# Kernel optimization log

Hardware: AMD Instinct MI355X
Metric: run time of the kernel (lower is better)

Reference implementation:

```python
"""Hybrid streaming-encoder residual block (DEPTH layers, pre-RMSNorm, parallel gated branches).

Each layer: h = RMSNorm(x); one combined input projection of h feeds three parallel branches
  A: chunked softmax attention (8 heads x 128) over a 9-chunk key band (own chunk + 8 previous),
     per-head QK-RMSNorm, learned per-head bias indexed by clipped relative distance;
  B: RWKV-7 time mixing (16 heads x 64): token-shift lerp, data-dependent decay, in-context
     learning rate, vector-valued delta-rule state update, per-head GroupNorm and bonus term;
  C: cross-attention (4 heads x 256) into 256 RMS-normalised memory tokens, QK-RMSNorm.
Every branch output is multiplied by a SiLU gate path of its own width (from the combined
projection), projected to D_MODEL, merged with per-channel sigmoid gates computed from h
(one gate per branch), then one output projection and the residual add.

Inputs: x (BATCH, SEQ, D_MODEL), mem (BATCH, N_MEM, D_MODEL), per-layer weights stacked on a
leading DEPTH axis. Output: (BATCH, SEQ, D_MODEL).
"""
import numpy as np
import jax
import jax.numpy as jnp
from jax import lax

D_MODEL = 2048
BATCH = 8
SEQ = 2048
DEPTH = 1

CHUNK = 64
N_MEM = 256
NORM_EPS = 1e-6
NEG_INF = -1e30

A_HEADS = 8
A_HEAD_DIM = 128
A_WIDTH = A_HEADS * A_HEAD_DIM
A_LEFT_CHUNKS = 8
A_BAND = (A_LEFT_CHUNKS + 1) * CHUNK
REL_CLIP = 128

B_HEADS = 16
B_HEAD_DIM = 64
B_WIDTH = B_HEADS * B_HEAD_DIM
DECAY_LORA = 64
ICLR_LORA = 64
GN_EPS = 64e-5

C_HEADS = 4
C_HEAD_DIM = 256
C_WIDTH = C_HEADS * C_HEAD_DIM

IN_SPLITS = (A_WIDTH,) * 4 + (B_WIDTH,) * 4 + (DECAY_LORA, ICLR_LORA) + (C_WIDTH,) * 2 + (D_MODEL,) * 3
IN_COLS = sum(IN_SPLITS)


def rms_norm(x, g):
    xf = x.astype(jnp.float32)
    y = xf * lax.rsqrt(jnp.mean(xf * xf, axis=-1, keepdims=True) + NORM_EPS)
    return (y * g.astype(jnp.float32)).astype(x.dtype)


def _rel_index():
    r = np.arange(CHUNK)[:, None]
    m = np.arange(A_BAND)[None, :]
    dist = r + A_LEFT_CHUNKS * CHUNK - m
    return np.clip(dist, -REL_CLIP, REL_CLIP) + REL_CLIP


def chunked_band_attention(q, k, v, rel_bias):
    bsz, s, h, dh = q.shape
    n_chunks = s // CHUNK
    pad = A_LEFT_CHUNKS * CHUNK
    kp = jnp.pad(k, ((0, 0), (pad, 0), (0, 0), (0, 0)))
    vp = jnp.pad(v, ((0, 0), (pad, 0), (0, 0), (0, 0)))
    bias = rel_bias[:, _rel_index()].astype(jnp.float32)
    band_pos = jnp.arange(A_BAND) - pad
    scale = dh ** -0.5

    def one_chunk(c):
        start = c * CHUNK
        qc = lax.dynamic_slice_in_dim(q, start, CHUNK, axis=1)
        kc = lax.dynamic_slice_in_dim(kp, start, A_BAND, axis=1)
        vc = lax.dynamic_slice_in_dim(vp, start, A_BAND, axis=1)
        sc = jnp.einsum('bqhd,bkhd->bhqk', qc, kc, preferred_element_type=jnp.float32) * scale + bias
        valid = (start + band_pos) >= 0
        sc = jnp.where(valid[None, None, None, :], sc, NEG_INF)
        p = jax.nn.softmax(sc, axis=-1)
        return jnp.einsum('bhqk,bkhd->bqhd', p.astype(vc.dtype), vc)

    out = lax.map(one_chunk, jnp.arange(n_chunks))
    return jnp.transpose(out, (1, 0, 2, 3, 4)).reshape(bsz, s, h * dh)


def token_shift_lerp(p, mu):
    prev = jnp.pad(p, ((0, 0), (1, 0), (0, 0)))[:, :-1]
    return p + mu * (prev - p)


def rwkv7_scan(r, decay, k, v, a_vec, b_vec):
    bsz, _, h, n = r.shape

    def step(state, inp):
        r_t, w_t, k_t, v_t, a_t, b_t = inp
        sa = jnp.einsum('bhij,bhj->bhi', state, a_t)
        state = state * w_t[:, :, None, :] + sa[..., None] * b_t[:, :, None, :] + v_t[..., None] * k_t[:, :, None, :]
        return state, jnp.einsum('bhij,bhj->bhi', state, r_t)

    xs = tuple(jnp.moveaxis(t, 1, 0) for t in (r, decay, k, v, a_vec, b_vec))
    s0 = jnp.zeros((bsz, h, n, n), jnp.float32)
    _, out = lax.scan(step, s0, xs)
    return jnp.moveaxis(out, 0, 1)


def rwkv7_time_mix(p_r, p_k, p_v, p_wd, p_ad, mu_rkv, mu_w, mu_a, w0, w2, a0, a2, k_k, k_a, r_k, ln_w, ln_b):
    f = lambda t: t.astype(jnp.float32)
    p_r, p_k, p_v, p_wd, p_ad = f(p_r), f(p_k), f(p_v), f(p_wd), f(p_ad)
    bsz, s, _ = p_r.shape
    r = token_shift_lerp(p_r, f(mu_rkv[0]))
    k = token_shift_lerp(p_k, f(mu_rkv[1]))
    v = token_shift_lerp(p_v, f(mu_rkv[2]))
    wd = token_shift_lerp(p_wd, f(mu_w))
    ad = token_shift_lerp(p_ad, f(mu_a))
    w = -jax.nn.softplus(-(f(w0) + jnp.tanh(wd) @ f(w2))) - 0.5
    decay = jnp.exp(-jnp.exp(w))
    a = jax.nn.sigmoid(f(a0) + ad @ f(a2))
    heads = lambda t: t.reshape(bsz, s, B_HEADS, B_HEAD_DIM)
    kk = heads(k * f(k_k))
    kk = kk * lax.rsqrt(jnp.maximum(jnp.sum(kk * kk, axis=-1, keepdims=True), 1e-24))
    k = k * (1.0 + (a - 1.0) * f(k_a))
    rh, kh, vh, ah, dh = heads(r), heads(k), heads(v), heads(a), heads(decay)
    o = rwkv7_scan(rh, dh, kh, vh, -kk, kk * ah)
    mean = jnp.mean(o, axis=-1, keepdims=True)
    var = jnp.mean(jnp.square(o - mean), axis=-1, keepdims=True)
    o = ((o - mean) * lax.rsqrt(var + GN_EPS)).reshape(bsz, s, B_WIDTH) * f(ln_w) + f(ln_b)
    bonus = jnp.sum(rh * kh * f(r_k), axis=-1, keepdims=True) * vh
    return o + bonus.reshape(bsz, s, B_WIDTH)


def memory_cross_attention(q, mk, mv):
    bsz, s, h, dh = q.shape
    sc = jnp.einsum('bshd,bmhd->bhsm', q, mk, preferred_element_type=jnp.float32) * (dh ** -0.5)
    p = jax.nn.softmax(sc, axis=-1)
    out = jnp.einsum('bhsm,bmhd->bshd', p.astype(mv.dtype), mv)
    return out.reshape(bsz, s, h * dh)


def hybrid_layer(x, mem, norm_g, w_in, a_q_g, a_k_g, a_rel_bias, w_up_a,
                 b_mu_rkv, b_mu_w, b_mu_a, b_w0, b_w2, b_a0, b_a2, b_k_k, b_k_a, b_r_k,
                 b_ln_w, b_ln_b, w_up_b, mem_norm_g, w_mem_kv, c_q_g, c_k_g, w_up_c, w_o):
    bsz, s, _ = x.shape
    h = rms_norm(x, norm_g)
    proj = h @ w_in
    offsets = np.cumsum(np.array(IN_SPLITS))[:-1].tolist()
    (aq, ak, av, az, br, bk, bv, bz, bwd, bad, cq, cz, ga, gb, gc) = jnp.split(proj, offsets, axis=-1)

    aq = rms_norm(aq.reshape(bsz, s, A_HEADS, A_HEAD_DIM), a_q_g)
    ak = rms_norm(ak.reshape(bsz, s, A_HEADS, A_HEAD_DIM), a_k_g)
    av = av.reshape(bsz, s, A_HEADS, A_HEAD_DIM)
    ya = chunked_band_attention(aq, ak, av, a_rel_bias) * jax.nn.silu(az)

    yb = rwkv7_time_mix(br, bk, bv, bwd, bad, b_mu_rkv, b_mu_w, b_mu_a, b_w0, b_w2, b_a0, b_a2,
                        b_k_k, b_k_a, b_r_k, b_ln_w, b_ln_b).astype(x.dtype) * jax.nn.silu(bz)

    m = rms_norm(mem, mem_norm_g)
    mk, mv = jnp.split(m @ w_mem_kv, 2, axis=-1)
    mk = rms_norm(mk.reshape(bsz, N_MEM, C_HEADS, C_HEAD_DIM), c_k_g)
    mv = mv.reshape(bsz, N_MEM, C_HEADS, C_HEAD_DIM)
    cq = rms_norm(cq.reshape(bsz, s, C_HEADS, C_HEAD_DIM), c_q_g)
    yc = memory_cross_attention(cq, mk, mv) * jax.nn.silu(cz)

    merged = (jax.nn.sigmoid(ga) * (ya @ w_up_a)
              + jax.nn.sigmoid(gb) * (yb @ w_up_b)
              + jax.nn.sigmoid(gc) * (yc @ w_up_c))
    return x + merged @ w_o


def setup_inputs(seed: int = 0) -> dict:
    key = jax.random.key(seed)
    ks = jax.random.split(key, 32)
    nrm = lambda k, shape, sc: jax.random.normal(k, shape, jnp.float32) * sc
    L = DEPTH
    return {
        "x": nrm(ks[0], (BATCH, SEQ, D_MODEL), 1.0),
        "mem": nrm(ks[1], (BATCH, N_MEM, D_MODEL), 1.0),
        "norm_g": 1.0 + nrm(ks[2], (L, D_MODEL), 0.1),
        "w_in": nrm(ks[3], (L, D_MODEL, IN_COLS), D_MODEL ** -0.5),
        "a_q_g": 1.0 + nrm(ks[4], (L, A_HEAD_DIM), 0.1),
        "a_k_g": 1.0 + nrm(ks[5], (L, A_HEAD_DIM), 0.1),
        "a_rel_bias": nrm(ks[6], (L, A_HEADS, 2 * REL_CLIP + 1), 0.5),
        "w_up_a": nrm(ks[7], (L, A_WIDTH, D_MODEL), A_WIDTH ** -0.5),
        "b_mu_rkv": jax.random.uniform(ks[8], (L, 3, B_WIDTH), jnp.float32),
        "b_mu_w": jax.random.uniform(ks[9], (L, DECAY_LORA), jnp.float32),
        "b_mu_a": jax.random.uniform(ks[10], (L, ICLR_LORA), jnp.float32),
        "b_w0": jax.random.uniform(ks[11], (L, B_WIDTH), jnp.float32, minval=-3.0, maxval=0.5),
        "b_w2": nrm(ks[12], (L, DECAY_LORA, B_WIDTH), 0.1),
        "b_a0": nrm(ks[13], (L, B_WIDTH), 0.5),
        "b_a2": nrm(ks[14], (L, ICLR_LORA, B_WIDTH), 0.1),
        "b_k_k": 0.85 + nrm(ks[15], (L, B_WIDTH), 0.05),
        "b_k_a": 1.0 + nrm(ks[16], (L, B_WIDTH), 0.05),
        "b_r_k": nrm(ks[17], (L, B_HEADS, B_HEAD_DIM), 0.1),
        "b_ln_w": 1.0 + nrm(ks[18], (L, B_WIDTH), 0.1),
        "b_ln_b": nrm(ks[19], (L, B_WIDTH), 0.02),
        "w_up_b": nrm(ks[20], (L, B_WIDTH, D_MODEL), B_WIDTH ** -0.5),
        "mem_norm_g": 1.0 + nrm(ks[21], (L, D_MODEL), 0.1),
        "w_mem_kv": nrm(ks[22], (L, D_MODEL, 2 * C_WIDTH), D_MODEL ** -0.5),
        "c_q_g": 1.0 + nrm(ks[23], (L, C_HEAD_DIM), 0.1),
        "c_k_g": 1.0 + nrm(ks[24], (L, C_HEAD_DIM), 0.1),
        "w_up_c": nrm(ks[25], (L, C_WIDTH, D_MODEL), C_WIDTH ** -0.5),
        "w_o": nrm(ks[26], (L, D_MODEL, D_MODEL), D_MODEL ** -0.5),
    }


def reference(x, mem, norm_g, w_in, a_q_g, a_k_g, a_rel_bias, w_up_a,
              b_mu_rkv, b_mu_w, b_mu_a, b_w0, b_w2, b_a0, b_a2, b_k_k, b_k_a, b_r_k,
              b_ln_w, b_ln_b, w_up_b, mem_norm_g, w_mem_kv, c_q_g, c_k_g, w_up_c, w_o):
    for l in range(DEPTH):
        x = hybrid_layer(x, mem, norm_g[l], w_in[l], a_q_g[l], a_k_g[l], a_rel_bias[l], w_up_a[l],
                         b_mu_rkv[l], b_mu_w[l], b_mu_a[l], b_w0[l], b_w2[l], b_a0[l], b_a2[l],
                         b_k_k[l], b_k_a[l], b_r_k[l], b_ln_w[l], b_ln_b[l], w_up_b[l],
                         mem_norm_g[l], w_mem_kv[l], c_q_g[l], c_k_g[l], w_up_c[l], w_o[l])
    return x
```

## Files before the change

kernel.hip:

```cpp
#include <hip/hip_runtime.h>
#include <hip/hip_cooperative_groups.h>
#include <cstdio>
namespace cg = cooperative_groups;

#define DI __device__ __forceinline__
#define LAS __attribute__((address_space(3)))
typedef unsigned short bf16_t;
typedef short bf16x8 __attribute__((ext_vector_type(8)));
typedef float f32x2 __attribute__((ext_vector_type(2)));
typedef float f32x4 __attribute__((ext_vector_type(4)));
typedef float f32x16 __attribute__((ext_vector_type(16)));
typedef unsigned u32x2 __attribute__((ext_vector_type(2)));
typedef unsigned u32x4 __attribute__((ext_vector_type(4)));
typedef __bf16 bf16v2 __attribute__((ext_vector_type(2)));

constexpr int T_TOK = 16384, DM = 2048, SEQ = 2048, NB = 8, NMEM = 256;
constexpr int INC = 16512;
constexpr int NTHREADS = 512;
constexpr int LDS_BYTES = 139264;

constexpr size_t SZ_WT = (size_t)INC * DM * 2;
constexpr size_t OFF_WT = 0;
constexpr size_t OFF_WMEM = OFF_WT + SZ_WT;
constexpr size_t OFF_WUA = OFF_WMEM + (size_t)2048 * 2048 * 2;
constexpr size_t OFF_WUB = OFF_WUA + (size_t)2048 * 1024 * 2;
constexpr size_t OFF_WUC = OFF_WUB + (size_t)2048 * 1024 * 2;
constexpr size_t OFF_WO = OFF_WUC + (size_t)2048 * 1024 * 2;
constexpr size_t OFF_H = OFF_WO + (size_t)2048 * 2048 * 2;
constexpr size_t OFF_M = OFF_H + (size_t)T_TOK * 2048 * 2;
constexpr size_t OFF_PA = OFF_M + (size_t)2048 * 2048 * 2;
constexpr size_t OFF_PB = OFF_PA + (size_t)T_TOK * 3072 * 2;
constexpr size_t OFF_PL = OFF_PB + (size_t)T_TOK * 4096 * 2;
constexpr size_t OFF_PC = OFF_PL + (size_t)T_TOK * 256 * 2;
constexpr size_t OFF_VT = OFF_PC + (size_t)T_TOK * 2048 * 2;
constexpr size_t OFF_MK = OFF_VT + (size_t)1024 * T_TOK * 2;
constexpr size_t OFF_MVT = OFF_MK + (size_t)2048 * 1024 * 2;
constexpr size_t OFF_CTR = OFF_MVT + (size_t)1024 * 2048 * 2;
constexpr size_t WS_END = OFF_CTR + 256;
constexpr size_t OFF_MERGED = OFF_PB;
constexpr size_t OFF_SCR = OFF_PB + (size_t)T_TOK * 2048 * 2;
constexpr size_t OFF_G = OFF_PA;
constexpr size_t SCR_PER_WG = 2 * 131072;
constexpr size_t OFF_YA = 0, OFF_YB = (size_t)T_TOK * 1024 * 2, OFF_YC = 2 * OFF_YB;

struct Params {
    const float* in[27];
    float* out;
    unsigned char* ws;
    int G; int pad;
};
enum { I_X = 0, I_MEM, I_NORMG, I_WIN, I_AQG, I_AKG, I_RELB, I_WUPA, I_MURKV, I_MUW, I_MUA, I_W0, I_W2, I_A0, I_A2, I_KK, I_KA, I_RK, I_LNW, I_LNB, I_WUPB,
       I_MEMG, I_WMEMKV, I_CQG, I_CKG, I_WUPC, I_WO };

DI unsigned pack2(float lo, float hi) { f32x2 v = {lo, hi}; bf16v2 b = __builtin_convertvector(v, bf16v2); return __builtin_bit_cast(unsigned, b); }
DI float bflo(unsigned u) { return __uint_as_float(u << 16); }
DI float bfhi(unsigned u) { return __uint_as_float(u & 0xffff0000u); }
DI float sigmoidf_(float x) { return __builtin_amdgcn_rcpf(1.0f + __expf(-x)); }
DI float siluf_(float x) { return x * sigmoidf_(x); }
DI float wave_sum(float v) {
#pragma unroll
    for (int o = 32; o > 0; o >>= 1) v += __shfl_xor(v, o);
    return v;
}
template <int CTRL> DI float dpp_mov(float x) { return __int_as_float(__builtin_amdgcn_update_dpp(0, __float_as_int(x), CTRL, 0xf, 0xf, false)); }
DI float reduce8(float x) {
    x += dpp_mov<0xB1>(x);
    x += dpp_mov<0x4E>(x);
    x += dpp_mov<0x141>(x);
    return x;
}
DI int crow(int i, int h) { return (i & 3) + 8 * (i >> 2) + 4 * h; }
#define MFMA32(a, b, c) __builtin_amdgcn_mfma_f32_32x32x16_bf16((a), (b), (c), 0, 0, 0)

struct TrTile { const float* src; bf16_t* dst; int R, C, tr, tc; };
DI void tr_load(const TrTile& t, f32x4& v0, f32x4& v1, int tid) {
    const int r = tid >> 3, cs = (tid & 7) * 8;
    const float* sp = t.src + (size_t)(t.tr * 64 + r) * t.C + t.tc * 64 + cs;
    v0 = *(const f32x4*)sp; v1 = *(const f32x4*)(sp + 4);
}
DI void tr_to_lds(const f32x4& v0, const f32x4& v1, float* lds, int tid) {
    const int r = tid >> 3, cs = (tid & 7) * 8;
    float* lp = lds + r * 65 + cs;
    lp[0] = v0[0]; lp[1] = v0[1]; lp[2] = v0[2]; lp[3] = v0[3]; lp[4] = v1[0]; lp[5] = v1[1]; lp[6] = v1[2]; lp[7] = v1[3];
}
DI void tr_store(const TrTile& t, const float* lds, int tid) {
    const int c = tid >> 3, ks = (tid & 7) * 8;
    u32x4 o;
    o[0] = pack2(lds[(ks + 0) * 65 + c], lds[(ks + 1) * 65 + c]);
    o[1] = pack2(lds[(ks + 2) * 65 + c], lds[(ks + 3) * 65 + c]);
    o[2] = pack2(lds[(ks + 4) * 65 + c], lds[(ks + 5) * 65 + c]);
    o[3] = pack2(lds[(ks + 6) * 65 + c], lds[(ks + 7) * 65 + c]);
    *(u32x4*)(t.dst + (size_t)(t.tc * 64 + c) * t.R + t.tr * 64 + ks) = o;
}
DI void rms_load(f32x4 (&v)[8], const float* __restrict__ x, int lane) {
#pragma unroll
    for (int i = 0; i < 8; ++i) v[i] = ((const f32x4*)x)[i * 64 + lane];
}
DI void rms_finish(const f32x4 (&v)[8], const float* __restrict__ g, bf16_t* __restrict__ out, int lane) {
    float ss = 0.f;
#pragma unroll
    for (int i = 0; i < 8; ++i) ss += v[i][0] * v[i][0] + v[i][1] * v[i][1] + v[i][2] * v[i][2] + v[i][3] * v[i][3];
    ss = wave_sum(ss);
    const float rstd = rsqrtf(ss * (1.0f / 2048.0f) + 1e-6f);
#pragma unroll
    for (int i = 0; i < 8; ++i) {
        const f32x4 g4 = ((const f32x4*)g)[i * 64 + lane];
        u32x2 o; o[0] = pack2(v[i][0] * rstd * g4[0], v[i][1] * rstd * g4[1]); o[1] = pack2(v[i][2] * rstd * g4[2], v[i][3] * rstd * g4[3]);
        ((u32x2*)out)[i * 64 + lane] = o;
    }
}
DI void phase0(const Params& p, unsigned char* smem) {
    float* lds = (float*)smem;
    const int G = p.G, c = blockIdx.x;
    if (c == 0 && threadIdx.x == 0) { *(unsigned*)(p.ws + OFF_CTR) = 0u; *(unsigned*)(p.ws + OFF_CTR + 64) = 0u; }
    constexpr int N_WIN = 32 * 258, N_SQ = 32 * 32, N_UP = 16 * 32;
    constexpr int NTR = N_WIN + N_SQ + 3 * N_UP + N_SQ;
    const int tid = threadIdx.x;
    auto tile_of = [&](int u, TrTile& t) {
        int l = u;
        if (l < N_WIN) { t = {p.in[I_WIN], (bf16_t*)(p.ws + OFF_WT), 2048, INC, l & 31, l >> 5}; return; }
        l -= N_WIN;
        if (l < N_SQ) { t = {p.in[I_WMEMKV], (bf16_t*)(p.ws + OFF_WMEM), 2048, 2048, l & 31, l >> 5}; return; }
        l -= N_SQ;
        if (l < 3 * N_UP) {
            const int w = l / N_UP; l -= w * N_UP;
            t = {w == 0 ? p.in[I_WUPA] : (w == 1 ? p.in[I_WUPB] : p.in[I_WUPC]), (bf16_t*)(p.ws + (w == 0 ? OFF_WUA : (w == 1 ? OFF_WUB : OFF_WUC))), 1024, 2048, l & 15, l >> 4}; return;
        }
        l -= 3 * N_UP;
        t = {p.in[I_WO], (bf16_t*)(p.ws + OFF_WO), 2048, 2048, l & 31, l >> 5};
    };
    {
        TrTile cur, nxt; f32x4 v0, v1;
        int u = c, par = 0;
        if (u < NTR) { tile_of(u, cur); tr_load(cur, v0, v1, tid); }
        for (; u < NTR; u += G) {
            float* buf = lds + par * (64 * 65);
            tr_to_lds(v0, v1, buf, tid);
            const bool more = u + G < NTR;
            if (more) { tile_of(u + G, nxt); tr_load(nxt, v0, v1, tid); }
            __syncthreads();
            tr_store(cur, buf, tid);
            cur = nxt; par ^= 1;
        }
    }
    {
        const int wid = tid >> 6, lane = tid & 63;
        auto row_ptrs = [&](int row, const float*& x, const float*& g, bf16_t*& o) {
            if (row < T_TOK) { x = p.in[I_X] + (size_t)row * 2048; g = p.in[I_NORMG]; o = (bf16_t*)(p.ws + OFF_H) + (size_t)row * 2048; }
            else { x = p.in[I_MEM] + (size_t)(row - T_TOK) * 2048; g = p.in[I_MEMG]; o = (bf16_t*)(p.ws + OFF_M) + (size_t)(row - T_TOK) * 2048; }
        };
        constexpr int NRG = (T_TOK + 2048) / 8;
        f32x4 va[8], vb[8];
        const float* x; const float* g; bf16_t* o;
        int rg = c;
        if (rg < NRG) { row_ptrs(rg * 8 + wid, x, g, o); rms_load(va, x, lane); }
        for (; rg < NRG; rg += 2 * G) {
            const float* x2; const float* g2; bf16_t* o2;
            const bool m1 = rg + G < NRG;
            if (m1) { row_ptrs((rg + G) * 8 + wid, x2, g2, o2); rms_load(vb, x2, lane); }
            rms_finish(va, g, o, lane);
            const bool m2 = rg + 2 * G < NRG;
            if (m2) { row_ptrs((rg + 2 * G) * 8 + wid, x, g, o); rms_load(va, x, lane); }
            if (m1) rms_finish(vb, g2, o2, lane);
        }
    }
    __syncthreads();
}

constexpr int BM = 256, BK = 64, HALF = 128, HTB = HALF * BK * 2;
DI int lds_byte(int r, int c) { const int st = (r >> 4) * 2 + (c >> 5), rr = r & 15, cc = c & 31, ob = rr * 64 + cc * 2; return st * 1024 + (ob ^ (((ob >> 9) & 1) << 5)); }
DI void stage_rc(int b, int& R, int& C) { const int st = b / 1024, sb = b % 1024, swz = sb ^ (((sb >> 9) & 1) << 5); R = (st >> 1) * 16 + swz / 64; C = (st & 1) * 32 + (swz % 64) / 2; }

enum { EPI_BF16 = 0, EPI_UP = 1, EPI_GATE = 2, EPI_SIG = 3, EPI_OUT = 4, EPI_UPG = 5 };
struct Unit { const char* A; const char* B; char* C; int K; int ldc; int kind; int aux; const float* X; const char* Gp; };

DI void epilogue(const f32x4 (&acc)[2][2][4][2], const Unit& u, int wr, int wc, int fr, int fq, int tid, char* scr) {
    if (u.kind == EPI_BF16) {
#pragma unroll
        for (int ai = 0; ai < 2; ++ai)
#pragma unroll
            for (int m = 0; m < 4; ++m) {
                bf16_t* rowp = (bf16_t*)u.C + (size_t)(ai * 128 + wr * 64 + m * 16 + fr) * u.ldc + wc * 32 + 4 * fq;
#pragma unroll
                for (int bj = 0; bj < 2; ++bj)
#pragma unroll
                    for (int n = 0; n < 2; ++n) {
                        const f32x4 a = acc[ai][bj][m][n]; u32x2 o; o[0] = pack2(a[0], a[1]); o[1] = pack2(a[2], a[3]);
                        *(u32x2*)(rowp + bj * 128 + n * 16) = o;
                    }
            }
    } else if (u.kind == EPI_OUT) {
#pragma unroll
        for (int ai = 0; ai < 2; ++ai)
#pragma unroll
            for (int m = 0; m < 4; ++m) {
                const size_t ro = (size_t)(ai * 128 + wr * 64 + m * 16 + fr) * 2048 + wc * 32 + 4 * fq;
#pragma unroll
                for (int bj = 0; bj < 2; ++bj)
#pragma unroll
                    for (int n = 0; n < 2; ++n) {
                        const f32x4 xv = *(const f32x4*)(u.X + ro + bj * 128 + n * 16);
                        *(f32x4*)((float*)u.C + ro + bj * 128 + n * 16) = acc[ai][bj][m][n] + xv;
                    }
            }
    } else if (u.kind == EPI_UP || u.kind == EPI_SIG) {
        const bool sg = u.kind == EPI_SIG;
        u32x2* sp = (u32x2*)(sg ? u.C : scr) + tid;
#pragma unroll
        for (int ai = 0; ai < 2; ++ai)
#pragma unroll
            for (int m = 0; m < 4; ++m) {
                asm volatile("" : "+v"(sp) : : "memory");
#pragma unroll
                for (int bj = 0; bj < 2; ++bj)
#pragma unroll
                    for (int n = 0; n < 2; ++n) {
                        f32x4 a = acc[ai][bj][m][n];
                        if (sg) { a[0] = sigmoidf_(a[0]); a[1] = sigmoidf_(a[1]); a[2] = sigmoidf_(a[2]); a[3] = sigmoidf_(a[3]); }
                        u32x2 o; o[0] = pack2(a[0], a[1]); o[1] = pack2(a[2], a[3]);
                        sp[(bj * 2 + n) * 512] = o;
                    }
                sp += 4 * 512;
            }
    } else {
        u32x2* sp = (u32x2*)scr + tid;
        const bool isg = u.kind == EPI_GATE;
        const u32x2* gp = isg ? (const u32x2*)scr + tid : (const u32x2*)u.Gp + tid;
        const int mode = u.aux;
#pragma unroll
        for (int ai = 0; ai < 2; ++ai)
#pragma unroll
            for (int m = 0; m < 4; ++m) {
                asm volatile("" : "+v"(sp), "+v"(gp) : : "memory");
                __builtin_amdgcn_sched_barrier(0);
                bf16_t* rowp = (bf16_t*)u.C + (size_t)(ai * 128 + wr * 64 + m * 16 + fr) * u.ldc + wc * 32 + 4 * fq;
#pragma unroll
                for (int bj = 0; bj < 2; ++bj)
#pragma unroll
                    for (int n = 0; n < 2; ++n) {
                        const int idx = (bj * 2 + n) * 512;
                        const u32x2 uu = gp[idx];
                        u32x2 mm = {0u, 0u};
                        if (mode != 0) mm = sp[idx + 16384];
                        f32x4 a = acc[ai][bj][m][n];
                        if (isg) { a[0] = sigmoidf_(a[0]); a[1] = sigmoidf_(a[1]); a[2] = sigmoidf_(a[2]); a[3] = sigmoidf_(a[3]); }
                        const float r0 = bflo(mm[0]) + a[0] * bflo(uu[0]);
                        const float r1 = bfhi(mm[0]) + a[1] * bfhi(uu[0]);
                        const float r2 = bflo(mm[1]) + a[2] * bflo(uu[1]);
                        const float r3 = bfhi(mm[1]) + a[3] * bfhi(uu[1]);
                        u32x2 o; o[0] = pack2(r0, r1); o[1] = pack2(r2, r3);
                        if (mode == 2) *(u32x2*)(rowp + bj * 128 + n * 16) = o; else sp[idx + 16384] = o;
                    }
                sp += 4 * 512; gp += 4 * 512;
            }
    }
}

DI bool p1_unit(const Params& p, int L, Unit& u) {
    if (L >= 2688) return false;
    u.K = 2048; u.kind = EPI_BF16; u.aux = 0; u.X = nullptr; u.Gp = nullptr;
    const char* ws = (const char*)p.ws;
    if (L < 2368) {
        const int gid = L / 296, rem = L - gid * 296, pm = gid * 8 + (rem & 7), ct = rem >> 3;
        int brow, col, ldc; size_t cb;
        if (ct < 8) { brow = ct * 256; cb = OFF_PA; col = ct * 256; ldc = 3072; }
        else if (ct < 12) { brow = 3072 + (ct - 8) * 256; cb = OFF_PA; col = 2048 + (ct - 8) * 256; ldc = 3072; }
        else if (ct < 28) { brow = 4096 + (ct - 12) * 256; cb = OFF_PB; col = (ct - 12) * 256; ldc = 4096; }
        else if (ct == 28) { brow = 8192; cb = OFF_PL; col = 0; ldc = 256; }
        else { brow = 8320 + (ct - 29) * 256; cb = OFF_PC; col = (ct - 29) * 256; ldc = 2048; }
        u.A = ws + OFF_H + (size_t)pm * 256 * 4096; u.B = ws + OFF_WT + (size_t)brow * 4096;
        u.C = (char*)p.ws + cb + ((size_t)pm * 256 * ldc + col) * 2; u.ldc = ldc;
    } else if (L < 2624) {
        const int l = L - 2368, pm = l & 3, pn = l >> 2;
        u.A = ws + OFF_WT + (size_t)(2048 + pm * 256) * 4096; u.B = ws + OFF_H + (size_t)pn * 256 * 4096;
        u.C = (char*)p.ws + OFF_VT + ((size_t)pm * 256 * T_TOK + pn * 256) * 2; u.ldc = T_TOK;
    } else if (L < 2656) {
        const int l = L - 2624, pm = l & 7, pn = l >> 3;
        u.A = ws + OFF_M + (size_t)pm * 256 * 4096; u.B = ws + OFF_WMEM + (size_t)pn * 256 * 4096;
        u.C = (char*)p.ws + OFF_MK + ((size_t)pm * 256 * 1024 + pn * 256) * 2; u.ldc = 1024;
    } else {
        const int l = L - 2656, pm = l & 3, pn = l >> 2;
        u.A = ws + OFF_WMEM + (size_t)(1024 + pm * 256) * 4096; u.B = ws + OFF_M + (size_t)pn * 256 * 4096;
        u.C = (char*)p.ws + OFF_MVT + ((size_t)pm * 256 * 2048 + pn * 256) * 2; u.ldc = 2048;
    }
    return true;
}
DI void tile_pmpn(int tl, int& pm, int& pn) { pm = (tl & 7) + 8 * (tl >> 6); pn = (tl >> 3) & 7; }
constexpr int PG_N = 1;
DI bool p3_unit(const Params& p, int cp, int ui, Unit& u) {
    if (ui >= 12 - PG_N) return false;
    const bool light = ui >= 6;
    int x, isgate; bool pre = false;
    if (!light) { x = ui >> 1; isgate = ui & 1; }
    else { const int li = ui - 6; if (li < PG_N) { x = li; isgate = 0; pre = true; } else { const int r = li - PG_N; x = PG_N + (r >> 1); isgate = r & 1; } }
    const int tl = light ? 256 + cp : cp;
    int pm, pn; tile_pmpn(tl, pm, pn);
    const char* ws = (const char*)p.ws; const char* yo = (const char*)p.out;
    u.X = nullptr; u.ldc = 2048; u.Gp = nullptr;
    u.C = (char*)p.ws + OFF_MERGED + ((size_t)pm * 256 * 2048 + pn * 256) * 2;
    if (!isgate) {
        u.K = 1024; u.kind = pre ? EPI_UPG : EPI_UP; u.aux = pre ? x : 0;
        u.A = yo + (size_t)x * OFF_YB + (size_t)pm * 256 * 2048;
        u.B = ws + (x == 0 ? OFF_WUA : (x == 1 ? OFF_WUB : OFF_WUC)) + (size_t)pn * 256 * 2048;
        if (pre) u.Gp = ws + OFF_G + (size_t)(cp * 3 + x) * 131072;
    } else {
        u.K = 2048; u.kind = EPI_GATE; u.aux = x;
        u.A = ws + OFF_H + (size_t)pm * 256 * 4096;
        u.B = ws + OFF_WT + (size_t)(10368 + 2048 * x + 256 * pn) * 4096;
    }
    return true;
}
DI bool pg_unit(const Params& p, int ui, Unit& u) {
    if (ui >= 2 * PG_N) return false;
    const int lt = 2 * ((int)blockIdx.x - 128) + ui / PG_N, x = ui % PG_N;
    int pm, pn; tile_pmpn(256 + lt, pm, pn);
    const char* ws = (const char*)p.ws;
    u.X = nullptr; u.ldc = 0; u.Gp = nullptr; u.aux = 0;
    u.K = 2048; u.kind = EPI_SIG;
    u.A = ws + OFF_H + (size_t)pm * 256 * 4096;
    u.B = ws + OFF_WT + (size_t)(10368 + 2048 * x + 256 * pn) * 4096;
    u.C = (char*)p.ws + OFF_G + (size_t)(lt * 3 + x) * 131072;
    return true;
}
DI bool p4_unit(const Params& p, int cp, int ui, Unit& u) {
    const int tl = cp + p.G * ui;
    if (tl >= 512) return false;
    int pm, pn; tile_pmpn(tl, pm, pn);
    const char* ws = (const char*)p.ws;
    u.K = 2048; u.kind = EPI_OUT; u.aux = 0; u.ldc = 2048; u.Gp = nullptr;
    u.A = ws + OFF_MERGED + (size_t)pm * 256 * 4096; u.B = ws + OFF_WO + (size_t)pn * 256 * 4096;
    u.C = (char*)(p.out + (size_t)pm * 256 * 2048 + pn * 256);
    u.X = p.in[I_X] + (size_t)pm * 256 * 2048 + pn * 256;
    return true;
}
template <int PH> DI bool get_unit(const Params& p, int cp, int ui, Unit& u) {
    if (PH == 1) return p1_unit(p, ui * p.G + cp, u);
    if (PH == 3) return p3_unit(p, cp, ui, u);
    if (PH == 5) return pg_unit(p, ui, u);
    return p4_unit(p, cp, ui, u);
}

template <int PH>
DI void gemm_phase(LAS unsigned char* lds, const Params& p) {
    int tid = threadIdx.x; asm volatile("" : "+v"(tid));
    const int wid = __builtin_amdgcn_readfirstlane(tid >> 6), lane = tid & 63, wr = wid >> 2, wc = wid & 3, fr = lane & 15, fq = lane >> 4;
    const int c = blockIdx.x, cp = (p.G & 7) == 0 ? (c & 7) * (p.G >> 3) + (c >> 3) : c;
    char* scr = (char*)p.ws + OFF_SCR + (size_t)c * SCR_PER_WG;
    int sR[2], sC[2];
#pragma unroll
    for (int i = 0; i < 2; ++i) stage_rc(tid * 16 + i * 8192, sR[i], sC[i]);
    const unsigned ldsw = (unsigned)wid * 1024u;
    const int aoff = lds_byte(wr * 64 + fr, fq * 8), boff = lds_byte(wc * 32 + fr, fq * 8);
#define G_SA(b, h) (((b) * 2 + (h)) * HTB)
#define G_SB(b, h) ((4 + (b) * 2 + (h)) * HTB)
#define G_STAGE(bufoff, gbase, KK) do { _Pragma("unroll") for (int _i = 0; _i < 2; ++_i) \
        __builtin_amdgcn_global_load_lds((const unsigned*)((gbase) + (size_t)(unsigned)((sR[_i] * (KK) + sC[_i]) * 2)), (LAS unsigned*)(lds + (bufoff) + ldsw + _i * 8192), 16, 0, 0); } while (0)
#define G_LDA(dst, b, h) do { _Pragma("unroll") for (int m = 0; m < 4; ++m) _Pragma("unroll") for (int k = 0; k < 2; ++k) dst[m][k] = *(const LAS bf16x8*)(lds + G_SA(b, h) + aoff + m * 2048 + k * 1024); } while (0)
#define G_LDB(dst, b, h) do { _Pragma("unroll") for (int n = 0; n < 2; ++n) _Pragma("unroll") for (int k = 0; k < 2; ++k) dst[n][k] = *(const LAS bf16x8*)(lds + G_SB(b, h) + boff + n * 2048 + k * 1024); } while (0)
#define G_MMA(ai, bj, At, Bt) do { __builtin_amdgcn_s_setprio(1); _Pragma("unroll") for (int m = 0; m < 4; ++m) _Pragma("unroll") for (int n = 0; n < 2; ++n) _Pragma("unroll") for (int k = 0; k < 2; ++k) \
        acc[ai][bj][m][n] = __builtin_amdgcn_mfma_f32_16x16x32_bf16(Bt[n][k], At[m][k], acc[ai][bj][m][n], 0, 0, 0); __builtin_amdgcn_s_setprio(0); } while (0)
#define G_WAIT_V(n) asm volatile("s_waitcnt vmcnt(" #n ")" ::: "memory")
#define G_WAIT_L(n) asm volatile("s_waitcnt lgkmcnt(" #n ")" ::: "memory")
#define G_BAR __builtin_amdgcn_s_barrier()
#define G_SCHED __builtin_amdgcn_sched_barrier(0)
    Unit cur, nxt; int ui = 0;
    if (!get_unit<PH>(p, cp, 0, cur)) return;
    f32x4 acc[2][2][4][2];
#pragma unroll
    for (int a = 0; a < 2; ++a)
#pragma unroll
        for (int b = 0; b < 2; ++b)
#pragma unroll
            for (int m = 0; m < 4; ++m)
#pragma unroll
                for (int n = 0; n < 2; ++n) acc[a][b][m][n] = (f32x4){0.f, 0.f, 0.f, 0.f};
    bf16x8 At[4][2], B0[2][2], B1[2][2];
    const char* cA = cur.A; const char* cB = cur.B; int Kc = cur.K;
    {
        const size_t hs = (size_t)HALF * Kc * 2;
        G_STAGE(G_SB(0, 0), cB, Kc); G_STAGE(G_SA(0, 0), cA, Kc); G_STAGE(G_SB(0, 1), cB + hs, Kc); G_STAGE(G_SA(0, 1), cA + hs, Kc);
        if (wr == 1) G_BAR;
        G_WAIT_V(4); G_BAR;
        G_STAGE(G_SB(1, 0), cB + 128, Kc); G_STAGE(G_SA(1, 0), cA + 128, Kc); G_STAGE(G_SB(1, 1), cB + hs + 128, Kc);
        G_WAIT_V(6); G_BAR;
    }
    for (;;) {
        const bool has_next = get_unit<PH>(p, cp, ui + 1, nxt);
        const char* nA = has_next ? nxt.A : cA; const char* nB = has_next ? nxt.B : cB; const int Kn = has_next ? nxt.K : Kc;
        const int nt = Kc / BK;
        const size_t hsc = (size_t)HALF * Kc * 2;
        for (int t = 0; t < nt; t += 2) {
            const bool last = (t == nt - 2);
            const char* a1 = cA + (size_t)(t + 1) * 128;
            const int K2 = last ? Kn : Kc;
            const size_t hs2 = (size_t)HALF * K2 * 2;
            const char* a2 = last ? nA : cA + (size_t)(t + 2) * 128; const char* b2 = last ? nB : cB + (size_t)(t + 2) * 128;
            const char* a3 = a2 + 128; const char* b3 = b2 + 128;
            G_LDB(B0, 0, 0); G_SCHED; G_LDA(At, 0, 0); G_STAGE(G_SA(1, 1), a1 + hsc, Kc);
            G_WAIT_L(8); G_BAR; G_WAIT_L(0); G_MMA(0, 0, At, B0); G_BAR; G_SCHED;
            G_LDB(B1, 0, 1); G_STAGE(G_SB(0, 0), b2, K2);
            G_BAR; G_WAIT_L(0); G_MMA(0, 1, At, B1); G_BAR;
            G_LDA(At, 0, 1); G_STAGE(G_SA(0, 0), a2, K2);
            G_BAR; G_WAIT_L(0); G_MMA(1, 0, At, B0); G_BAR; G_SCHED;
            G_STAGE(G_SB(0, 1), b2 + hs2, K2);
            G_WAIT_V(6); G_BAR; G_MMA(1, 1, At, B1); G_BAR;
            G_LDB(B0, 1, 0); G_SCHED; G_LDA(At, 1, 0); G_STAGE(G_SA(0, 1), a2 + hs2, K2);
            G_WAIT_L(8); G_BAR; G_WAIT_L(0); G_MMA(0, 0, At, B0); G_BAR; G_SCHED;
            G_LDB(B1, 1, 1); G_STAGE(G_SB(1, 0), b3, K2);
            G_BAR; G_WAIT_L(0); G_MMA(0, 1, At, B1); G_BAR;
            G_LDA(At, 1, 1); G_STAGE(G_SA(1, 0), a3, K2);
            G_BAR; G_WAIT_L(0); G_MMA(1, 0, At, B0); G_BAR; G_SCHED;
            G_STAGE(G_SB(1, 1), b3 + hs2, K2);
            G_WAIT_V(6); G_BAR; G_MMA(1, 1, At, B1); G_BAR;
        }
        epilogue(acc, cur, wr, wc, fr, fq, tid, scr);
        if (!has_next) break;
#pragma unroll
        for (int a = 0; a < 2; ++a)
#pragma unroll
            for (int b = 0; b < 2; ++b)
#pragma unroll
                for (int m = 0; m < 4; ++m)
#pragma unroll
                    for (int n = 0; n < 2; ++n) acc[a][b][m][n] = (f32x4){0.f, 0.f, 0.f, 0.f};
        cur = nxt; cA = nA; cB = nB; Kc = Kn; ++ui;
    }
    G_WAIT_V(0);
    if (wr == 0) G_BAR;
    G_BAR;
}

constexpr int SB_W = 0, SB_KK = 8192, SB_BV = 16384, SB_KP = 24576, SB_R = 32768, SB_V = 40960, SB_O = 49152, SB_SIZE = 57344;
constexpr int SC_AWD = 114688, SC_AAD = 119296;
constexpr int SC_ASTR = 144;
DI void ld8(const bf16_t* ptr, float (&f)[8]) {
    const u32x4 v = *(const u32x4*)ptr;
#pragma unroll
    for (int i = 0; i < 4; ++i) { f[2 * i] = bflo(v[i]); f[2 * i + 1] = bfhi(v[i]); }
}
struct ScanOps { f32x4 w0, w1, a0, a1, b0, b1, k0, k1, r0, r1; f32x2 v; };
DI void scan_load(ScanOps& o, const LAS unsigned char* bp, const LAS unsigned char* vp) {
    o.w0 = *(const LAS f32x4*)(bp + SB_W); o.w1 = *(const LAS f32x4*)(bp + SB_W + 16);
    o.a0 = *(const LAS f32x4*)(bp + SB_KK); o.a1 = *(const LAS f32x4*)(bp + SB_KK + 16);
    o.b0 = *(const LAS f32x4*)(bp + SB_BV); o.b1 = *(const LAS f32x4*)(bp + SB_BV + 16);
    o.k0 = *(const LAS f32x4*)(bp + SB_KP); o.k1 = *(const LAS f32x4*)(bp + SB_KP + 16);
    o.r0 = *(const LAS f32x4*)(bp + SB_R); o.r1 = *(const LAS f32x4*)(bp + SB_R + 16);
    o.v = *(const LAS f32x2*)vp;
}
DI f32x2 lo2(f32x4 x) { return (f32x2){x[0], x[1]}; }
DI f32x2 hi2(f32x4 x) { return (f32x2){x[2], x[3]}; }
DI f32x2 splat2(float x) { return (f32x2){x, x}; }
DI void scan_step(f32x2 (&S0)[4], f32x2 (&S1)[4], const ScanOps& o, LAS unsigned char* op, bool wr) {
    const f32x2 kk[4] = {lo2(o.a0), hi2(o.a0), lo2(o.a1), hi2(o.a1)};
    f32x2 p0 = S0[0] * kk[0], p1 = S1[0] * kk[0];
#pragma unroll
    for (int q = 1; q < 4; ++q) { p0 = __builtin_elementwise_fma(S0[q], kk[q], p0); p1 = __builtin_elementwise_fma(S1[q], kk[q], p1); }
    const float sa0 = -reduce8(p0[0] + p0[1]), sa1 = -reduce8(p1[0] + p1[1]);
    const f32x2 ww[4] = {lo2(o.w0), hi2(o.w0), lo2(o.w1), hi2(o.w1)};
    const f32x2 bb[4] = {lo2(o.b0), hi2(o.b0), lo2(o.b1), hi2(o.b1)};
    const f32x2 kv[4] = {lo2(o.k0), hi2(o.k0), lo2(o.k1), hi2(o.k1)};
    const f32x2 rr[4] = {lo2(o.r0), hi2(o.r0), lo2(o.r1), hi2(o.r1)};
    const f32x2 v0 = splat2(o.v[0]), v1 = splat2(o.v[1]), s0 = splat2(sa0), s1 = splat2(sa1);
#pragma unroll
    for (int q = 0; q < 4; ++q) {
        const f32x2 t0 = __builtin_elementwise_fma(bb[q], s0, kv[q] * v0), t1 = __builtin_elementwise_fma(bb[q], s1, kv[q] * v1);
        S0[q] = __builtin_elementwise_fma(S0[q], ww[q], t0); S1[q] = __builtin_elementwise_fma(S1[q], ww[q], t1);
    }
    f32x2 q0 = S0[0] * rr[0], q1 = S1[0] * rr[0];
#pragma unroll
    for (int q = 1; q < 4; ++q) { q0 = __builtin_elementwise_fma(S0[q], rr[q], q0); q1 = __builtin_elementwise_fma(S1[q], rr[q], q1); }
    const float o0 = reduce8(q0[0] + q0[1]), o1 = reduce8(q1[0] + q1[1]);
    if (wr) *(LAS f32x2*)op = (f32x2){o0, o1};
}
DI void scan_item(const Params& p, unsigned char* smem, int item) {
    const int b = item >> 4, h = item & 15;
    int tid = threadIdx.x; asm volatile("" : "+v"(tid));
    const int wid = __builtin_amdgcn_readfirstlane(tid >> 6), lane = tid & 63;
    const bf16_t* PB = (const bf16_t*)(p.ws + OFF_PB);
    const bf16_t* PL = (const bf16_t*)(p.ws + OFF_PL);
    bf16_t* YB = (bf16_t*)((char*)p.out + OFF_YB);
    LAS unsigned char* lds = (LAS unsigned char*)smem;
    const bool helper = wid >= 4;
    const int hw = wid & 3, mat = hw >> 1, tn = hw & 1, mr = lane & 31, mh = lane >> 5;
    bf16x8 Bf[4];
    float w0c = 0.f, a0c = 0.f, kac = 0.f;
    if (helper) {
        const float* Wx = (mat == 0 ? p.in[I_W2] : p.in[I_A2]) + h * 64 + tn * 32 + mr;
#pragma unroll
        for (int s = 0; s < 4; ++s) {
            u32x4 pk;
#pragma unroll
            for (int jj = 0; jj < 4; ++jj) pk[jj] = pack2(Wx[(size_t)(16 * s + 8 * mh + 2 * jj) * 1024], Wx[(size_t)(16 * s + 8 * mh + 2 * jj + 1) * 1024]);
            Bf[s] = __builtin_bit_cast(bf16x8, pk);
        }
        const int cj = h * 64 + tn * 32 + mr;
        w0c = p.in[I_W0][cj]; a0c = p.in[I_A0][cj]; kac = p.in[I_KA][cj];
    }
    const int ht = tid & 255, et = ht >> 3, eg = ht & 7, ec = h * 64 + eg * 8;
    float muw[8], mua[8], mur[8], muk[8], muv[8], kkc[8], rkc[8], lnw[8], lnb[8];
    {
        auto ldc = [&](const float* src, float (&d)[8]) { const f32x4 a = *(const f32x4*)src, bq = *(const f32x4*)(src + 4); d[0] = a[0]; d[1] = a[1]; d[2] = a[2]; d[3] = a[3]; d[4] = bq[0]; d[5] = bq[1]; d[6] = bq[2]; d[7] = bq[3]; };
        ldc(p.in[I_MUW] + eg * 8, muw); ldc(p.in[I_MUA] + eg * 8, mua);
        ldc(p.in[I_MURKV] + ec, mur); ldc(p.in[I_MURKV] + 1024 + ec, muk); ldc(p.in[I_MURKV] + 2048 + ec, muv);
        ldc(p.in[I_KK] + ec, kkc); ldc(p.in[I_RK] + ec, rkc); ldc(p.in[I_LNW] + ec, lnw); ldc(p.in[I_LNB] + ec, lnb);
    }
    u32x4 L[10]; u32x4 Z;
#pragma unroll
    for (int i = 0; i < 10; ++i) L[i] = (u32x4){0u, 0u, 0u, 0u};
    Z = (u32x4){0u, 0u, 0u, 0u};
    auto loadA = [&](int ch) {
        const size_t row = (size_t)b * SEQ + ch * 32 + et;
        const size_t prow = (ch * 32 + et) > 0 ? row - 1 : row;
        L[0] = *(const u32x4*)(PL + row * 256 + eg * 8); L[1] = *(const u32x4*)(PL + prow * 256 + eg * 8);
        L[2] = *(const u32x4*)(PL + row * 256 + 64 + eg * 8); L[3] = *(const u32x4*)(PL + prow * 256 + 64 + eg * 8);
#pragma unroll
        for (int q = 0; q < 3; ++q) { L[4 + 2 * q] = *(const u32x4*)(PB + row * 4096 + q * 1024 + ec); L[5 + 2 * q] = *(const u32x4*)(PB + prow * 4096 + q * 1024 + ec); }
    };
    auto loadZ = [&](int ch) { Z = *(const u32x4*)(PB + ((size_t)b * SEQ + ch * 32 + et) * 4096 + 3072 + ec); };
    auto unp = [&](const u32x4& v, float (&f)[8]) {
#pragma unroll
        for (int i = 0; i < 4; ++i) { f[2 * i] = bflo(v[i]); f[2 * i + 1] = bfhi(v[i]); } };
    auto stepA = [&](int ch, int buf) {
        const float pm = (ch * 32 + et) > 0 ? 1.0f : 0.0f;
        LAS unsigned char* bb = lds + buf * SB_SIZE;
        float cur[8], prv[8], x[8];
        unp(L[0], cur); unp(L[1], prv);
        u32x4 o;
#pragma unroll
        for (int i = 0; i < 8; ++i) { const float xx = cur[i] + muw[i] * (prv[i] * pm - cur[i]); x[i] = 1.0f - 2.0f * __builtin_amdgcn_rcpf(1.0f + __expf(2.0f * xx)); }
        o[0] = pack2(x[0], x[1]); o[1] = pack2(x[2], x[3]); o[2] = pack2(x[4], x[5]); o[3] = pack2(x[6], x[7]);
        *(LAS u32x4*)(lds + SC_AWD + et * SC_ASTR + eg * 16) = o;
        unp(L[2], cur); unp(L[3], prv);
#pragma unroll
        for (int i = 0; i < 8; ++i) x[i] = cur[i] + mua[i] * (prv[i] * pm - cur[i]);
        o[0] = pack2(x[0], x[1]); o[1] = pack2(x[2], x[3]); o[2] = pack2(x[4], x[5]); o[3] = pack2(x[6], x[7]);
        *(LAS u32x4*)(lds + SC_AAD + et * SC_ASTR + eg * 16) = o;
#pragma unroll
        for (int q = 0; q < 3; ++q) {
            unp(L[4 + 2 * q], cur); unp(L[5 + 2 * q], prv);
#pragma unroll
            for (int i = 0; i < 8; ++i) { const float m = q == 0 ? mur[i] : (q == 1 ? muk[i] : muv[i]); x[i] = cur[i] + m * (prv[i] * pm - cur[i]); }
            const int dsto = (q == 0 ? SB_R : (q == 1 ? SB_KP : SB_V)) + et * 256 + eg * 32;
            *(LAS f32x4*)(bb + dsto) = (f32x4){x[0], x[1], x[2], x[3]};
            *(LAS f32x4*)(bb + dsto + 16) = (f32x4){x[4], x[5], x[6], x[7]};
            if (q == 1) {
                float kk[8]; float ss = 0.f;
#pragma unroll
                for (int i = 0; i < 8; ++i) { kk[i] = x[i] * kkc[i]; ss += kk[i] * kk[i]; }
                ss = reduce8(ss);
                const float rn = rsqrtf(fmaxf(ss, 1e-24f));
                *(LAS f32x4*)(bb + SB_KK + et * 256 + eg * 32) = (f32x4){kk[0] * rn, kk[1] * rn, kk[2] * rn, kk[3] * rn};
                *(LAS f32x4*)(bb + SB_KK + et * 256 + eg * 32 + 16) = (f32x4){kk[4] * rn, kk[5] * rn, kk[6] * rn, kk[7] * rn};
            }
        }
    };
    auto stepB = [&](int buf) {
        LAS unsigned char* bb = lds + buf * SB_SIZE;
        f32x16 acc;
#pragma unroll
        for (int i = 0; i < 16; ++i) acc[i] = 0.f;
        const int abase = (mat == 0 ? SC_AWD : SC_AAD) + mr * SC_ASTR + mh * 16;
#pragma unroll
        for (int s = 0; s < 4; ++s) { const bf16x8 a = *(const LAS bf16x8*)(lds + abase + s * 32); acc = MFMA32(a, Bf[s], acc); }
        const int jcol = tn * 32 + mr;
#pragma unroll
        for (int i = 0; i < 16; ++i) {
            const int t = crow(i, mh);
            if (mat == 0) {
                const float y = -(w0c + acc[i]);
                const float sp = fmaxf(y, 0.f) + __logf(1.0f + __expf(-fabsf(y)));
                const float w = -sp - 0.5f;
                *(LAS float*)(bb + SB_W + t * 256 + jcol * 4) = __expf(-__expf(w));
            } else {
                const float a = sigmoidf_(a0c + acc[i]);
                const float kl = *(LAS float*)(bb + SB_KP + t * 256 + jcol * 4);
                const float kk = *(LAS float*)(bb + SB_KK + t * 256 + jcol * 4);
                *(LAS float*)(bb + SB_KP + t * 256 + jcol * 4) = kl * (1.0f + (a - 1.0f) * kac);
                *(LAS float*)(bb + SB_BV + t * 256 + jcol * 4) = kk * a;
            }
        }
    };
    auto epi = [&](int ch, int buf) {
        const size_t row = (size_t)b * SEQ + ch * 32 + et;
        LAS unsigned char* bb = lds + buf * SB_SIZE;
        const f32x4 o0 = *(const LAS f32x4*)(bb + SB_O + et * 256 + eg * 32), o1 = *(const LAS f32x4*)(bb + SB_O + et * 256 + eg * 32 + 16);
        float o[8] = {o0[0], o0[1], o0[2], o0[3], o1[0], o1[1], o1[2], o1[3]};
        float sm = 0.f;
#pragma unroll
        for (int i = 0; i < 8; ++i) sm += o[i];
        const float mean = reduce8(sm) * (1.0f / 64.0f);
        float sv = 0.f;
#pragma unroll
        for (int i = 0; i < 8; ++i) { const float d = o[i] - mean; sv += d * d; }
        const float rstd = rsqrtf(reduce8(sv) * (1.0f / 64.0f) + 64e-5f);
        const f32x4 r0 = *(const LAS f32x4*)(bb + SB_R + et * 256 + eg * 32), r1 = *(const LAS f32x4*)(bb + SB_R + et * 256 + eg * 32 + 16);
        const f32x4 k0 = *(const LAS f32x4*)(bb + SB_KP + et * 256 + eg * 32), k1 = *(const LAS f32x4*)(bb + SB_KP + et * 256 + eg * 32 + 16);
        float bs = r0[0] * k0[0] * rkc[0] + r0[1] * k0[1] * rkc[1] + r0[2] * k0[2] * rkc[2] + r0[3] * k0[3] * rkc[3]
                 + r1[0] * k1[0] * rkc[4] + r1[1] * k1[1] * rkc[5] + r1[2] * k1[2] * rkc[6] + r1[3] * k1[3] * rkc[7];
        bs = reduce8(bs);
        const f32x4 v0 = *(const LAS f32x4*)(bb + SB_V + et * 256 + eg * 32), v1 = *(const LAS f32x4*)(bb + SB_V + et * 256 + eg * 32 + 16);
        float z[8]; unp(Z, z);
        float y[8];
#pragma unroll
        for (int i = 0; i < 8; ++i) {
            const float vv = i < 4 ? v0[i] : v1[i - 4];
            y[i] = ((o[i] - mean) * rstd * lnw[i] + lnb[i] + bs * vv) * siluf_(z[i]);
        }
        u32x4 ov; ov[0] = pack2(y[0], y[1]); ov[1] = pack2(y[2], y[3]); ov[2] = pack2(y[4], y[5]); ov[3] = pack2(y[6], y[7]);
        *(u32x4*)(YB + row * 1024 + ec) = ov;
    };

    if (helper) {
        loadA(0); stepA(0, 0); loadA(1);
        __syncthreads();
        stepB(0);
        __syncthreads();
#pragma unroll 1
        for (int ch = 0; ch < SEQ / 32; ++ch) {
            const int buf = ch & 1;
            if (ch > 0) epi(ch - 1, buf ^ 1);
            if (ch + 1 < SEQ / 32) stepA(ch + 1, buf ^ 1);
            if (ch + 2 < SEQ / 32) loadA(ch + 2);
            __syncthreads();
            if (ch + 1 < SEQ / 32) stepB(buf ^ 1);
            loadZ(ch);
            __syncthreads();
        }
        epi(SEQ / 32 - 1, 1);
        __syncthreads();
    } else {
        const int il = lane >> 3, jl = lane & 7, row0 = (wid & 3) * 16 + il * 2;
        f32x2 S0[4], S1[4];
#pragma unroll
        for (int q = 0; q < 4; ++q) { S0[q] = (f32x2){0.f, 0.f}; S1[q] = (f32x2){0.f, 0.f}; }
        __syncthreads();
        __syncthreads();
#pragma unroll 1
        for (int ch = 0; ch < SEQ / 32; ++ch) {
            const int buf = ch & 1;
            const LAS unsigned char* bp = lds + buf * SB_SIZE + jl * 32;
            const LAS unsigned char* vp = lds + buf * SB_SIZE + SB_V + row0 * 4;
            LAS unsigned char* op = lds + buf * SB_SIZE + SB_O + row0 * 4;
#pragma unroll 1
            for (int half = 0; half < 2; ++half) {
                ScanOps oa, ob;
                scan_load(oa, bp + half * 16 * 256, vp + half * 16 * 256);
#pragma unroll 1
                for (int t = half * 16; t < half * 16 + 16; t += 2) {
                    scan_load(ob, bp + (t + 1) * 256, vp + (t + 1) * 256);
                    scan_step(S0, S1, oa, op + t * 256, jl == 0);
                    scan_load(oa, bp + (t + 2) * 256, vp + (t + 2) * 256);
                    scan_step(S0, S1, ob, op + (t + 1) * 256, jl == 0);
                }
                __syncthreads();
            }
        }
        __syncthreads();
    }
}

template <int HD> struct AttnCfg { static constexpr int KSTR = HD * 2 + 16, VSTR = 136, VROWS = HD, K_OFF = 0, V_OFF = 64 * KSTR, BIAS_OFF = V_OFF + VROWS * VSTR; };

template <int HD>
DI void attn_load_q(bf16x8 (&Qf)[HD / 16], const bf16_t* qrow, const float* g, float scale, int mh) {
    u32x4 raw[HD / 16]; float ss = 0.f;
#pragma unroll
    for (int s = 0; s < HD / 16; ++s) {
        raw[s] = *(const u32x4*)(qrow + 16 * s + 8 * mh);
#pragma unroll
        for (int i = 0; i < 4; ++i) { const float a = bflo(raw[s][i]), bb = bfhi(raw[s][i]); ss += a * a + bb * bb; }
    }
    ss += __shfl_xor(ss, 32);
    const float rstd = rsqrtf(ss * (1.0f / HD) + 1e-6f) * scale;
#pragma unroll
    for (int s = 0; s < HD / 16; ++s) {
        const f32x4 g0 = *(const f32x4*)(g + 16 * s + 8 * mh), g1 = *(const f32x4*)(g + 16 * s + 8 * mh + 4);
        u32x4 o;
        o[0] = pack2(bflo(raw[s][0]) * rstd * g0[0], bfhi(raw[s][0]) * rstd * g0[1]);
        o[1] = pack2(bflo(raw[s][1]) * rstd * g0[2], bfhi(raw[s][1]) * rstd * g0[3]);
        o[2] = pack2(bflo(raw[s][2]) * rstd * g1[0], bfhi(raw[s][2]) * rstd * g1[1]);
        o[3] = pack2(bflo(raw[s][3]) * rstd * g1[2], bfhi(raw[s][3]) * rstd * g1[3]);
        Qf[s] = __builtin_bit_cast(bf16x8, o);
    }
}
template <int HD> struct KVRegs { u32x4 k[HD / 64]; u32x4 v[HD == 128 ? 2 : 4]; };
template <int HD>
DI void attn_fetch(KVRegs<HD>& R, const bf16_t* ksrc, size_t ldk, const bf16_t* vsrc, size_t ldv, int tid) {
    constexpr int EPT = HD / 8;
    const int key = tid >> 3, part = tid & 7;
    const bf16_t* src = ksrc + (size_t)key * ldk + part * EPT;
#pragma unroll
    for (int v = 0; v < EPT / 8; ++v) R.k[v] = *(const u32x4*)(src + v * 8);
    constexpr int TPR = 512 / HD, KPT = 64 / TPR;
    const int d = tid / TPR, vpart = tid % TPR;
    const bf16_t* vs = vsrc + (size_t)d * ldv + vpart * KPT;
#pragma unroll
    for (int v = 0; v < KPT / 8; ++v) R.v[v] = *(const u32x4*)(vs + v * 8);
}
template <int HD>
DI void attn_commit(const KVRegs<HD>& R, LAS unsigned char* lds, const float* gk, int tid) {
    constexpr int EPT = HD / 8;
    const int key = tid >> 3, part = tid & 7;
    float ss = 0.f;
#pragma unroll
    for (int v = 0; v < EPT / 8; ++v)
#pragma unroll
        for (int i = 0; i < 4; ++i) { const float a = bflo(R.k[v][i]), bb = bfhi(R.k[v][i]); ss += a * a + bb * bb; }
    ss = reduce8(ss);
    const float rstd = rsqrtf(ss * (1.0f / HD) + 1e-6f);
#pragma unroll
    for (int v = 0; v < EPT / 8; ++v) {
        const float* gp = gk + part * EPT + v * 8;
        const f32x4 g0 = *(const f32x4*)gp, g1 = *(const f32x4*)(gp + 4);
        u32x4 o;
        o[0] = pack2(bflo(R.k[v][0]) * rstd * g0[0], bfhi(R.k[v][0]) * rstd * g0[1]);
        o[1] = pack2(bflo(R.k[v][1]) * rstd * g0[2], bfhi(R.k[v][1]) * rstd * g0[3]);
        o[2] = pack2(bflo(R.k[v][2]) * rstd * g1[0], bfhi(R.k[v][2]) * rstd * g1[1]);
        o[3] = pack2(bflo(R.k[v][3]) * rstd * g1[2], bfhi(R.k[v][3]) * rstd * g1[3]);
        *(LAS u32x4*)(lds + AttnCfg<HD>::K_OFF + key * AttnCfg<HD>::KSTR + (part * EPT + v * 8) * 2) = o;
    }
    constexpr int TPR = 512 / HD, KPT = 64 / TPR;
    const int d = tid / TPR, vpart = tid % TPR;
#pragma unroll
    for (int v = 0; v < KPT / 8; ++v) {
        LAS unsigned char* dp = lds + AttnCfg<HD>::V_OFF + d * AttnCfg<HD>::VSTR + (vpart * KPT + v * 8) * 2;
        *(LAS u32x2*)dp = (u32x2){R.v[v][0], R.v[v][1]};
        *(LAS u32x2*)(dp + 8) = (u32x2){R.v[v][2], R.v[v][3]};
    }
}
template <int HD, bool BIAS, bool QLDS>
DI void attn_chunk(const bf16x8 (&Qf)[HD / 16], const LAS unsigned char* qp, f32x16 (&O)[4], float& m_run, float& l_run, const LAS unsigned char* lds, int dbase, int mr, int mh, int qk_delta) {
#pragma unroll 1
    for (int kt = 0; kt < 2; ++kt) {
        f32x16 sc;
#pragma unroll
        for (int i = 0; i < 16; ++i) sc[i] = 0.f;
        const LAS unsigned char* kp = lds + AttnCfg<HD>::K_OFF + (kt * 32 + mr) * AttnCfg<HD>::KSTR + mh * 16;
#pragma unroll
        for (int s = 0; s < HD / 16; ++s) { if ((s & 3) == 0) __builtin_amdgcn_sched_barrier(0); const bf16x8 a = *(const LAS bf16x8*)(kp + s * 32); const bf16x8 qb = QLDS ? *(const LAS bf16x8*)(qp + s * 32) : Qf[s]; sc = MFMA32(a, qb, sc); }
        float mx = -1e30f;
        if (BIAS) {
            if (qk_delta >= 192) {
                const float cb = *(const LAS float*)(lds + AttnCfg<HD>::BIAS_OFF + 256 * 4);
#pragma unroll
                for (int i = 0; i < 16; ++i) sc[i] += cb;
            } else {
#pragma unroll
                for (int i = 0; i < 16; ++i) {
                    int dist = qk_delta + mr - (kt * 32 + crow(i, mh));
                    dist = dist < -128 ? -128 : (dist > 128 ? 128 : dist);
                    sc[i] += *(const LAS float*)(lds + AttnCfg<HD>::BIAS_OFF + (dist + 128) * 4);
                }
            }
        }
#pragma unroll
        for (int i = 0; i < 16; ++i) mx = fmaxf(mx, sc[i]);
        mx = fmaxf(mx, __shfl_xor(mx, 32));
        const float m_new = fmaxf(m_run, mx), alpha = __builtin_amdgcn_exp2f(m_run - m_new);
        float ls = 0.f;
#pragma unroll
        for (int i = 0; i < 16; ++i) { const float pv = __builtin_amdgcn_exp2f(sc[i] - m_new); sc[i] = pv; ls += pv; }
        l_run = l_run * alpha + ls;
        if (__builtin_amdgcn_ballot_w64(m_new > m_run) != 0ull) {
#pragma unroll
            for (int dt = 0; dt < 4; ++dt)
#pragma unroll
                for (int i = 0; i < 16; ++i) O[dt][i] *= alpha;
        }
        m_run = m_new;
#pragma unroll
        for (int s2 = 0; s2 < 2; ++s2) {
            u32x4 pk;
#pragma unroll
            for (int j = 0; j < 4; ++j) pk[j] = pack2(sc[8 * s2 + 2 * j], sc[8 * s2 + 2 * j + 1]);
            const bf16x8 pb = __builtin_bit_cast(bf16x8, pk);
#pragma unroll
            for (int dt = 0; dt < 4; ++dt) {
                const LAS unsigned char* vp = lds + AttnCfg<HD>::V_OFF + (dbase + dt * 32 + mr) * AttnCfg<HD>::VSTR + (kt * 32 + 16 * s2 + 4 * mh) * 2;
                const u32x2 lo = *(const LAS u32x2*)vp, hi = *(const LAS u32x2*)(vp + 16);
                const u32x4 va = {lo[0], lo[1], hi[0], hi[1]};
                O[dt] = MFMA32(__builtin_bit_cast(bf16x8, va), pb, O[dt]);
            }
        }
    }
}
DI void attn_store(const f32x16 (&O)[4], float l_run, const bf16_t* zrow, bf16_t* yrow, int mh) {
    const float lt = l_run + __shfl_xor(l_run, 32);
    const float inv = 1.0f / lt;
#pragma unroll
    for (int dt = 0; dt < 4; ++dt)
#pragma unroll
        for (int g = 0; g < 4; ++g) {
            const int d = dt * 32 + 8 * g + 4 * mh;
            const u32x2 zz = *(const u32x2*)(zrow + d);
            u32x2 o;
            o[0] = pack2(O[dt][4 * g] * inv * siluf_(bflo(zz[0])), O[dt][4 * g + 1] * inv * siluf_(bfhi(zz[0])));
            o[1] = pack2(O[dt][4 * g + 2] * inv * siluf_(bflo(zz[1])), O[dt][4 * g + 3] * inv * siluf_(bfhi(zz[1])));
            *(u32x2*)(yrow + d) = o;
        }
}

DI void attnA_item(const Params& p, unsigned char* smem, int item) {
    const int b = item >> 6, head = (item >> 3) & 7, cgp = item & 7;
    int tid = threadIdx.x; asm volatile("" : "+v"(tid));
    const int wid = tid >> 6, lane = tid & 63, mr = lane & 31, mh = lane >> 5;
    LAS unsigned char* lds = (LAS unsigned char*)smem;
    const bf16_t* PA = (const bf16_t*)(p.ws + OFF_PA);
    const bf16_t* VT = (const bf16_t*)(p.ws + OFF_VT);
    bf16_t* YA = (bf16_t*)((char*)p.out + OFF_YA);
    const int cw = cgp * 4 + (wid >> 1), qt = wid & 1;
    const size_t qrow = (size_t)b * SEQ + cw * 64 + qt * 32 + mr;
    if (tid < 257) *(LAS float*)(lds + AttnCfg<128>::BIAS_OFF + tid * 4) = p.in[I_RELB][head * 257 + tid] * 1.4426950408889634f;
    bf16x8 Qf[8];
    attn_load_q<128>(Qf, PA + qrow * 3072 + head * 128, p.in[I_AQG], 0.08838834764831845f * 1.4426950408889634f, mh);
    f32x16 O[4];
#pragma unroll
    for (int dt = 0; dt < 4; ++dt)
#pragma unroll
        for (int i = 0; i < 16; ++i) O[dt][i] = 0.f;
    float m_run = -1e30f, l_run = 0.f;
    const int kc0 = cgp * 4 - 8 < 0 ? 0 : cgp * 4 - 8, kc1 = cgp * 4 + 3;
    const bf16_t* kbase = PA + (size_t)b * SEQ * 3072 + 1024 + head * 128;
    const bf16_t* vbase = VT + (size_t)(head * 128) * T_TOK + (size_t)b * SEQ;
    KVRegs<128> R;
    attn_fetch<128>(R, kbase + (size_t)kc0 * 64 * 3072, 3072, vbase + kc0 * 64, T_TOK, tid);
    for (int kc = kc0; kc <= kc1; ++kc) {
        __syncthreads();
        attn_commit<128>(R, lds, p.in[I_AKG], tid);
        __syncthreads();
        if (kc < kc1) attn_fetch<128>(R, kbase + (size_t)(kc + 1) * 64 * 3072, 3072, vbase + (kc + 1) * 64, T_TOK, tid);
        if (kc >= cw - 8 && kc <= cw)
            attn_chunk<128, true, false>(Qf, lds, O, m_run, l_run, lds, 0, mr, mh, (cw - kc) * 64 + qt * 32);
    }
    attn_store(O, l_run, PA + qrow * 3072 + 2048 + head * 128, YA + qrow * 1024 + head * 128, mh);
    __syncthreads();
    if (tid == 0) __hip_atomic_fetch_add((unsigned*)(p.ws + OFF_CTR + 64), 1u, __ATOMIC_RELAXED, __HIP_MEMORY_SCOPE_AGENT);
}
DI void attnC_item(const Params& p, unsigned char* smem, int item) {
    const int b = item >> 6, hc = (item >> 4) & 3, qg = item & 15;
    int tid = threadIdx.x; asm volatile("" : "+v"(tid));
    const int wid = tid >> 6, lane = tid & 63, mr = lane & 31, mh = lane >> 5;
    LAS unsigned char* lds = (LAS unsigned char*)smem;
    const bf16_t* PC = (const bf16_t*)(p.ws + OFF_PC);
    const bf16_t* MK = (const bf16_t*)(p.ws + OFF_MK);
    const bf16_t* MVT = (const bf16_t*)(p.ws + OFF_MVT);
    bf16_t* YC = (bf16_t*)((char*)p.out + OFF_YC);
    const int qt = wid >> 1, dh = wid & 1;
    const size_t qrow = (size_t)b * SEQ + qg * 128 + qt * 32 + mr;
    constexpr int Q_OFF = AttnCfg<256>::V_OFF + 256 * AttnCfg<256>::VSTR;
    __syncthreads();
    {
        bf16x8 Qf[16];
        attn_load_q<256>(Qf, PC + qrow * 2048 + hc * 256, p.in[I_CQG], 0.0625f * 1.4426950408889634f, mh);
        if (dh == 0) {
#pragma unroll
            for (int s = 0; s < 16; ++s) *(LAS bf16x8*)(lds + Q_OFF + (qt * 32 + mr) * 528 + s * 32 + mh * 16) = Qf[s];
        }
    }
    const LAS unsigned char* qp = lds + Q_OFF + (qt * 32 + mr) * 528 + mh * 16;
    bf16x8 Qd[16];
    f32x16 O[4];
#pragma unroll
    for (int dt = 0; dt < 4; ++dt)
#pragma unroll
        for (int i = 0; i < 16; ++i) O[dt][i] = 0.f;
    float m_run = -1e30f, l_run = 0.f;
    const bf16_t* kbase = MK + (size_t)b * NMEM * 1024 + hc * 256;
    const bf16_t* vbase = MVT + (size_t)(hc * 256) * 2048 + (size_t)b * NMEM;
    KVRegs<256> R;
    attn_fetch<256>(R, kbase, 1024, vbase, 2048, tid);
    for (int kc = 0; kc < 4; ++kc) {
        __syncthreads();
        attn_commit<256>(R, lds, p.in[I_CKG], tid);
        __syncthreads();
        if (kc < 3) attn_fetch<256>(R, kbase + (size_t)(kc + 1) * 64 * 1024, 1024, vbase + (kc + 1) * 64, 2048, tid);
        attn_chunk<256, false, true>(Qd, qp, O, m_run, l_run, lds, dh * 128, mr, mh, 0);
    }
    attn_store(O, l_run, PC + qrow * 2048 + 1024 + hc * 256 + dh * 128, YC + qrow * 1024 + hc * 256 + dh * 128, mh);
    __syncthreads();
}
DI void phase2(const Params& p, unsigned char* smem) {
    const int c = blockIdx.x;
    if (c < 128) scan_item(p, smem, c);
    for (int it = c + p.G; it < 128 && c < 128; it += p.G) scan_item(p, smem, it);
    unsigned* ctr = (unsigned*)(p.ws + OFF_CTR);
    LAS int* sitem = (LAS int*)((LAS unsigned char*)smem + LDS_BYTES - 16);
    auto fetch = [&]() -> int {
        __syncthreads();
        if (threadIdx.x == 0) *sitem = (int)atomicAdd(ctr, 1u);
        __syncthreads();
        return *sitem;
    };
    int item = fetch();
    while (item < 512) { attnA_item(p, smem, item); item = fetch(); }
    while (item < 1024) { attnC_item(p, smem, item - 512); item = fetch(); }
    if (blockIdx.x >= 128 && p.G == 256) {
        if (threadIdx.x == 0) { while (__hip_atomic_load((unsigned*)(p.ws + OFF_CTR + 64), __ATOMIC_RELAXED, __HIP_MEMORY_SCOPE_AGENT) < 512u) __builtin_amdgcn_s_sleep(8); }
        __syncthreads();
        gemm_phase<5>((LAS unsigned char*)smem, p);
    }
}

__global__ void __launch_bounds__(NTHREADS) hybrid_fwd(Params p) {
    extern __shared__ __attribute__((aligned(16))) unsigned char smem[];
    cg::grid_group grid = cg::this_grid();
#ifndef PHMASK
#define PHMASK 31
#endif
    if (PHMASK & 1) phase0(p, smem);
    grid.sync();
    if (PHMASK & 2) gemm_phase<1>((LAS unsigned char*)smem, p);
    grid.sync();
    if (PHMASK & 4) phase2(p, smem);
    grid.sync();
    if (PHMASK & 8) gemm_phase<3>((LAS unsigned char*)smem, p);
    grid.sync();
    if (PHMASK & 16) gemm_phase<4>((LAS unsigned char*)smem, p);
}

extern "C" void kernel_launch(void* const* d_in, const int* in_sizes, int n_in, void* d_out, int out_size, void* d_ws, size_t ws_size, hipStream_t stream) {
    static int grid_blocks = 0;
    if (grid_blocks == 0) {
        if (n_in != 27 || ws_size < WS_END || out_size != T_TOK * DM) { fprintf(stderr, "kernel_launch: unexpected shapes (n_in %d ws %zu out %d)\n", n_in, ws_size, out_size); grid_blocks = -1; return; }
        int dev = 0, cus = 0, per_cu = 0;
        hipGetDevice(&dev);
        hipDeviceGetAttribute(&cus, hipDeviceAttributeMultiprocessorCount, dev);
        if (hipFuncSetAttribute((const void*)hybrid_fwd, hipFuncAttributeMaxDynamicSharedMemorySize, LDS_BYTES) != hipSuccess) { fprintf(stderr, "kernel_launch: hipFuncSetAttribute failed\n"); grid_blocks = -1; return; }
        if (hipOccupancyMaxActiveBlocksPerMultiprocessor(&per_cu, (const void*)hybrid_fwd, NTHREADS, LDS_BYTES) != hipSuccess || per_cu < 1) { fprintf(stderr, "kernel_launch: occupancy query failed (%d)\n", per_cu); grid_blocks = -1; return; }
        grid_blocks = cus * 1;
        if (grid_blocks != 256) { fprintf(stderr, "kernel_launch: built for 256 CUs, found %d\n", cus); grid_blocks = -1; return; }
    }
    if (grid_blocks < 0) return;
    Params p{};
    for (int i = 0; i < 27; ++i) p.in[i] = (const float*)d_in[i];
    p.out = (float*)d_out; p.ws = (unsigned char*)d_ws; p.G = grid_blocks; p.pad = 0;
    void* args[] = {&p};
    hipError_t e = hipLaunchCooperativeKernel((const void*)hybrid_fwd, dim3(grid_blocks), dim3(NTHREADS), args, LDS_BYTES, stream);
    if (e != hipSuccess) fprintf(stderr, "cooperative launch failed: %s (grid %d)\n", hipGetErrorString(e), grid_blocks);
}
```

Before: 2.019 ms.

## Rebalance gate GEMMs into phase 1, remap B columns, and tweak scan/attention inner loops

Moves some sigmoid-gate GEMM tiles out of phase 3 into an extra pass after phase 1, run on blocks 128 and up, with those tiles stored in spare space inside the output buffer. It also permutes which B rows each GEMM tile stages so the epilogues can write 16-byte vectors, and software-pipelines the gate/merge operand loads in the epilogue. The RWKV scan reductions become paired DPP asm, attention K gains are preloaded into registers, and QK MFMA uses two accumulators. This combines load balancing, store vectorisation and instruction-level tweaks, and it risks correctness through the column remapping and the reuse of the output buffer as scratch.

```diff
diff --git a/kernel.hip b/kernel.hip
--- a/kernel.hip
+++ b/kernel.hip
@@ -42,6 +42,7 @@
 constexpr size_t OFF_G = OFF_PA;
 constexpr size_t SCR_PER_WG = 2 * 131072;
 constexpr size_t OFF_YA = 0, OFF_YB = (size_t)T_TOK * 1024 * 2, OFF_YC = 2 * OFF_YB;
+constexpr size_t OFF_G2 = 3 * OFF_YB;
 
 struct Params {
     const float* in[27];
@@ -180,29 +181,40 @@
         for (int ai = 0; ai < 2; ++ai)
 #pragma unroll
             for (int m = 0; m < 4; ++m) {
-                bf16_t* rowp = (bf16_t*)u.C + (size_t)(ai * 128 + wr * 64 + m * 16 + fr) * u.ldc + wc * 32 + 4 * fq;
-#pragma unroll
-                for (int bj = 0; bj < 2; ++bj)
-#pragma unroll
-                    for (int n = 0; n < 2; ++n) {
-                        const f32x4 a = acc[ai][bj][m][n]; u32x2 o; o[0] = pack2(a[0], a[1]); o[1] = pack2(a[2], a[3]);
-                        *(u32x2*)(rowp + bj * 128 + n * 16) = o;
-                    }
+                bf16_t* rowp = (bf16_t*)u.C + (size_t)(ai * 128 + wr * 64 + m * 16 + fr) * u.ldc + wc * 64 + 16 * fq;
+#pragma unroll
+                for (int bj = 0; bj < 2; ++bj) {
+                    const f32x4 a0 = acc[ai][bj][m][0], a1 = acc[ai][bj][m][1];
+                    u32x4 o; o[0] = pack2(a0[0], a0[1]); o[1] = pack2(a0[2], a0[3]); o[2] = pack2(a1[0], a1[1]); o[3] = pack2(a1[2], a1[3]);
+                    *(u32x4*)(rowp + bj * 8) = o;
+                }
             }
     } else if (u.kind == EPI_OUT) {
-#pragma unroll
-        for (int ai = 0; ai < 2; ++ai)
-#pragma unroll
-            for (int m = 0; m < 4; ++m) {
-                const size_t ro = (size_t)(ai * 128 + wr * 64 + m * 16 + fr) * 2048 + wc * 32 + 4 * fq;
-#pragma unroll
-                for (int bj = 0; bj < 2; ++bj)
-#pragma unroll
-                    for (int n = 0; n < 2; ++n) {
-                        const f32x4 xv = *(const f32x4*)(u.X + ro + bj * 128 + n * 16);
-                        *(f32x4*)((float*)u.C + ro + bj * 128 + n * 16) = acc[ai][bj][m][n] + xv;
-                    }
+        const size_t ro0 = (size_t)(wr * 64 + fr) * 2048 + wc * 64 + 16 * fq;
+        const float* xp = u.X + ro0; float* op = (float*)u.C + ro0;
+#pragma unroll
+        for (int ai = 0; ai < 2; ++ai) {
+#pragma unroll
+            for (int mp = 0; mp < 2; ++mp) {
+                asm volatile("" : "+v"(xp), "+v"(op) : : "memory");
+                f32x4 xv[2][4];
+#pragma unroll
+                for (int mm = 0; mm < 2; ++mm)
+#pragma unroll
+                    for (int q = 0; q < 4; ++q) xv[mm][q] = *(const f32x4*)(xp + mm * 16 * 2048 + q * 4);
+                asm volatile("" ::: "memory");
+#pragma unroll
+                for (int mm = 0; mm < 2; ++mm) {
+                    const int m = mp * 2 + mm;
+#pragma unroll
+                    for (int bj = 0; bj < 2; ++bj)
+#pragma unroll
+                        for (int n = 0; n < 2; ++n) *(f32x4*)(op + mm * 16 * 2048 + bj * 8 + n * 4) = acc[ai][bj][m][n] + xv[mm][bj * 2 + n];
+                }
+                xp += 32 * 2048; op += 32 * 2048;
             }
+            xp += 64 * 2048; op += 64 * 2048;
+        }
     } else if (u.kind == EPI_UP || u.kind == EPI_SIG) {
         const bool sg = u.kind == EPI_SIG;
         u32x2* sp = (u32x2*)(sg ? u.C : scr) + tid;
@@ -227,37 +239,60 @@
         const bool isg = u.kind == EPI_GATE;
         const u32x2* gp = isg ? (const u32x2*)scr + tid : (const u32x2*)u.Gp + tid;
         const int mode = u.aux;
+        u32x2 uu[2][4], mm[2][4];
+        auto issue = [&](int slot) {
+#pragma unroll
+            for (int q = 0; q < 4; ++q) { uu[slot][q] = gp[q * 512]; mm[slot][q] = (u32x2){0u, 0u}; if (mode != 0) mm[slot][q] = sp[q * 512 + 16384]; }
+        };
+        issue(0);
 #pragma unroll
         for (int ai = 0; ai < 2; ++ai)
 #pragma unroll
             for (int m = 0; m < 4; ++m) {
+                const int g = ai * 4 + m, cur = g & 1;
+                u32x2* spc = sp;
+                sp += 4 * 512; gp += 4 * 512;
                 asm volatile("" : "+v"(sp), "+v"(gp) : : "memory");
+                if (g < 7) issue(cur ^ 1);
                 __builtin_amdgcn_sched_barrier(0);
-                bf16_t* rowp = (bf16_t*)u.C + (size_t)(ai * 128 + wr * 64 + m * 16 + fr) * u.ldc + wc * 32 + 4 * fq;
+                bf16_t* rowp = (bf16_t*)u.C + (size_t)(ai * 128 + wr * 64 + m * 16 + fr) * u.ldc + wc * 64 + 16 * fq;
 #pragma unroll
                 for (int bj = 0; bj < 2; ++bj)
 #pragma unroll
                     for (int n = 0; n < 2; ++n) {
-                        const int idx = (bj * 2 + n) * 512;
-                        const u32x2 uu = gp[idx];
-                        u32x2 mm = {0u, 0u};
-                        if (mode != 0) mm = sp[idx + 16384];
+                        const int q = bj * 2 + n;
+                        const u32x2 u2 = uu[cur][q], m2 = mm[cur][q];
                         f32x4 a = acc[ai][bj][m][n];
                         if (isg) { a[0] = sigmoidf_(a[0]); a[1] = sigmoidf_(a[1]); a[2] = sigmoidf_(a[2]); a[3] = sigmoidf_(a[3]); }
-                        const float r0 = bflo(mm[0]) + a[0] * bflo(uu[0]);
-                        const float r1 = bfhi(mm[0]) + a[1] * bfhi(uu[0]);
-                        const float r2 = bflo(mm[1]) + a[2] * bflo(uu[1]);
-                        const float r3 = bfhi(mm[1]) + a[3] * bfhi(uu[1]);
+                        const float r0 = bflo(m2[0]) + a[0] * bflo(u2[0]);
+                        const float r1 = bfhi(m2[0]) + a[1] * bfhi(u2[0]);
+                        const float r2 = bflo(m2[1]) + a[2] * bflo(u2[1]);
+                        const float r3 = bfhi(m2[1]) + a[3] * bfhi(u2[1]);
                         u32x2 o; o[0] = pack2(r0, r1); o[1] = pack2(r2, r3);
-                        if (mode == 2) *(u32x2*)(rowp + bj * 128 + n * 16) = o; else sp[idx + 16384] = o;
+                        if (mode == 2) *(u32x2*)(rowp + bj * 8 + n * 4) = o; else spc[q * 512 + 16384] = o;
                     }
-                sp += 4 * 512; gp += 4 * 512;
             }
     }
 }
 
+DI void tile_pmpn(int tl, int& pm, int& pn) { pm = (tl & 7) + 8 * (tl >> 6); pn = (tl >> 3) & 7; }
+DI const char* gate_tile_ptr(const Params& p, int g) {
+    const unsigned long long a0 = (unsigned long long)p.out + OFF_G2 + (unsigned long long)g * 131072ull, a1 = (unsigned long long)p.ws + OFF_G + (unsigned long long)(g - 128) * 131072ull;
+    return (const char*)(g < 128 ? a0 : a1);
+}
+DI void gate_unit(const Params& p, int g, Unit& u) {
+    const int lt = g >> 1, x = g & 1;
+    int pm, pn; tile_pmpn(256 + lt, pm, pn);
+    const char* ws = (const char*)p.ws;
+    u.X = nullptr; u.ldc = 0; u.Gp = nullptr; u.aux = 0;
+    u.K = 2048; u.kind = EPI_SIG;
+    u.A = ws + OFF_H + (size_t)pm * 256 * 4096;
+    u.B = ws + OFF_WT + (size_t)(10368 + 2048 * x + 256 * pn) * 4096;
+    u.C = (char*)gate_tile_ptr(p, g);
+}
 DI bool p1_unit(const Params& p, int L, Unit& u) {
     if (L >= 2688) return false;
+
     u.K = 2048; u.kind = EPI_BF16; u.aux = 0; u.X = nullptr; u.Gp = nullptr;
     const char* ws = (const char*)p.ws;
     if (L < 2368) {
@@ -285,8 +320,7 @@
     }
     return true;
 }
-DI void tile_pmpn(int tl, int& pm, int& pn) { pm = (tl & 7) + 8 * (tl >> 6); pn = (tl >> 3) & 7; }
-constexpr int PG_N = 1;
+constexpr int PG_N = 2;
 DI bool p3_unit(const Params& p, int cp, int ui, Unit& u) {
     if (ui >= 12 - PG_N) return false;
     const bool light = ui >= 6;
@@ -302,7 +336,7 @@
         u.K = 1024; u.kind = pre ? EPI_UPG : EPI_UP; u.aux = pre ? x : 0;
         u.A = yo + (size_t)x * OFF_YB + (size_t)pm * 256 * 2048;
         u.B = ws + (x == 0 ? OFF_WUA : (x == 1 ? OFF_WUB : OFF_WUC)) + (size_t)pn * 256 * 2048;
-        if (pre) u.Gp = ws + OFF_G + (size_t)(cp * 3 + x) * 131072;
+        if (pre) u.Gp = gate_tile_ptr(p, 2 * cp + x);
     } else {
         u.K = 2048; u.kind = EPI_GATE; u.aux = x;
         u.A = ws + OFF_H + (size_t)pm * 256 * 4096;
@@ -311,15 +345,8 @@
     return true;
 }
 DI bool pg_unit(const Params& p, int ui, Unit& u) {
-    if (ui >= 2 * PG_N) return false;
-    const int lt = 2 * ((int)blockIdx.x - 128) + ui / PG_N, x = ui % PG_N;
-    int pm, pn; tile_pmpn(256 + lt, pm, pn);
-    const char* ws = (const char*)p.ws;
-    u.X = nullptr; u.ldc = 0; u.Gp = nullptr; u.aux = 0;
-    u.K = 2048; u.kind = EPI_SIG;
-    u.A = ws + OFF_H + (size_t)pm * 256 * 4096;
-    u.B = ws + OFF_WT + (size_t)(10368 + 2048 * x + 256 * pn) * 4096;
-    u.C = (char*)p.ws + OFF_G + (size_t)(lt * 3 + x) * 131072;
+    if (ui >= 3) return false;
+    gate_unit(p, 128 + 3 * ((int)blockIdx.x - 128) + ui, u);
     return true;
 }
 DI bool p4_unit(const Params& p, int cp, int ui, Unit& u) {
@@ -337,6 +364,7 @@
     if (PH == 1) return p1_unit(p, ui * p.G + cp, u);
     if (PH == 3) return p3_unit(p, cp, ui, u);
     if (PH == 5) return pg_unit(p, ui, u);
+    if (PH == 7) { if (ui >= 1 || cp < 128) return false; gate_unit(p, cp - 128, u); return true; }
     return p4_unit(p, cp, ui, u);
 }
 
@@ -349,12 +377,19 @@
     int sR[2], sC[2];
 #pragma unroll
     for (int i = 0; i < 2; ++i) stage_rc(tid * 16 + i * 8192, sR[i], sC[i]);
+    int sRB[2][2];
+#pragma unroll
+    for (int bj = 0; bj < 2; ++bj)
+#pragma unroll
+        for (int i = 0; i < 2; ++i) { const int R = sR[i]; sRB[bj][i] = 64 * (R >> 5) + 16 * ((R >> 2) & 3) + 8 * bj + 4 * ((R >> 4) & 1) + (R & 3); }
     const unsigned ldsw = (unsigned)wid * 1024u;
     const int aoff = lds_byte(wr * 64 + fr, fq * 8), boff = lds_byte(wc * 32 + fr, fq * 8);
 #define G_SA(b, h) (((b) * 2 + (h)) * HTB)
 #define G_SB(b, h) ((4 + (b) * 2 + (h)) * HTB)
 #define G_STAGE(bufoff, gbase, KK) do { _Pragma("unroll") for (int _i = 0; _i < 2; ++_i) \
         __builtin_amdgcn_global_load_lds((const unsigned*)((gbase) + (size_t)(unsigned)((sR[_i] * (KK) + sC[_i]) * 2)), (LAS unsigned*)(lds + (bufoff) + ldsw + _i * 8192), 16, 0, 0); } while (0)
+#define G_STAGE_B(bufoff, gbase, KK, bj) do { _Pragma("unroll") for (int _i = 0; _i < 2; ++_i) \
+        __builtin_amdgcn_global_load_lds((const unsigned*)((gbase) + (size_t)(unsigned)((sRB[bj][_i] * (KK) + sC[_i]) * 2)), (LAS unsigned*)(lds + (bufoff) + ldsw + _i * 8192), 16, 0, 0); } while (0)
 #define G_LDA(dst, b, h) do { _Pragma("unroll") for (int m = 0; m < 4; ++m) _Pragma("unroll") for (int k = 0; k < 2; ++k) dst[m][k] = *(const LAS bf16x8*)(lds + G_SA(b, h) + aoff + m * 2048 + k * 1024); } while (0)
 #define G_LDB(dst, b, h) do { _Pragma("unroll") for (int n = 0; n < 2; ++n) _Pragma("unroll") for (int k = 0; k < 2; ++k) dst[n][k] = *(const LAS bf16x8*)(lds + G_SB(b, h) + boff + n * 2048 + k * 1024); } while (0)
 #define G_MMA(ai, bj, At, Bt) do { __builtin_amdgcn_s_setprio(1); _Pragma("unroll") for (int m = 0; m < 4; ++m) _Pragma("unroll") for (int n = 0; n < 2; ++n) _Pragma("unroll") for (int k = 0; k < 2; ++k) \
@@ -378,10 +413,10 @@
     const char* cA = cur.A; const char* cB = cur.B; int Kc = cur.K;
     {
         const size_t hs = (size_t)HALF * Kc * 2;
-        G_STAGE(G_SB(0, 0), cB, Kc); G_STAGE(G_SA(0, 0), cA, Kc); G_STAGE(G_SB(0, 1), cB + hs, Kc); G_STAGE(G_SA(0, 1), cA + hs, Kc);
+        G_STAGE_B(G_SB(0, 0), cB, Kc, 0); G_STAGE(G_SA(0, 0), cA, Kc); G_STAGE_B(G_SB(0, 1), cB, Kc, 1); G_STAGE(G_SA(0, 1), cA + hs, Kc);
         if (wr == 1) G_BAR;
         G_WAIT_V(4); G_BAR;
-        G_STAGE(G_SB(1, 0), cB + 128, Kc); G_STAGE(G_SA(1, 0), cA + 128, Kc); G_STAGE(G_SB(1, 1), cB + hs + 128, Kc);
+        G_STAGE_B(G_SB(1, 0), cB + 128, Kc, 0); G_STAGE(G_SA(1, 0), cA + 128, Kc); G_STAGE_B(G_SB(1, 1), cB + 128, Kc, 1);
         G_WAIT_V(6); G_BAR;
     }
     for (;;) {
@@ -398,19 +433,19 @@
             const char* a3 = a2 + 128; const char* b3 = b2 + 128;
             G_LDB(B0, 0, 0); G_SCHED; G_LDA(At, 0, 0); G_STAGE(G_SA(1, 1), a1 + hsc, Kc);
             G_WAIT_L(8); G_BAR; G_WAIT_L(0); G_MMA(0, 0, At, B0); G_BAR; G_SCHED;
-            G_LDB(B1, 0, 1); G_STAGE(G_SB(0, 0), b2, K2);
+            G_LDB(B1, 0, 1); G_STAGE_B(G_SB(0, 0), b2, K2, 0);
             G_BAR; G_WAIT_L(0); G_MMA(0, 1, At, B1); G_BAR;
             G_LDA(At, 0, 1); G_STAGE(G_SA(0, 0), a2, K2);
             G_BAR; G_WAIT_L(0); G_MMA(1, 0, At, B0); G_BAR; G_SCHED;
-            G_STAGE(G_SB(0, 1), b2 + hs2, K2);
+            G_STAGE_B(G_SB(0, 1), b2, K2, 1);
             G_WAIT_V(6); G_BAR; G_MMA(1, 1, At, B1); G_BAR;
             G_LDB(B0, 1, 0); G_SCHED; G_LDA(At, 1, 0); G_STAGE(G_SA(0, 1), a2 + hs2, K2);
             G_WAIT_L(8); G_BAR; G_WAIT_L(0); G_MMA(0, 0, At, B0); G_BAR; G_SCHED;
-            G_LDB(B1, 1, 1); G_STAGE(G_SB(1, 0), b3, K2);
+            G_LDB(B1, 1, 1); G_STAGE_B(G_SB(1, 0), b3, K2, 0);
             G_BAR; G_WAIT_L(0); G_MMA(0, 1, At, B1); G_BAR;
             G_LDA(At, 1, 1); G_STAGE(G_SA(1, 0), a3, K2);
             G_BAR; G_WAIT_L(0); G_MMA(1, 0, At, B0); G_BAR; G_SCHED;
-            G_STAGE(G_SB(1, 1), b3 + hs2, K2);
+            G_STAGE_B(G_SB(1, 1), b3, K2, 1);
             G_WAIT_V(6); G_BAR; G_MMA(1, 1, At, B1); G_BAR;
         }
         epilogue(acc, cur, wr, wc, fr, fq, tid, scr);
@@ -450,17 +485,33 @@
 DI f32x2 lo2(f32x4 x) { return (f32x2){x[0], x[1]}; }
 DI f32x2 hi2(f32x4 x) { return (f32x2){x[2], x[3]}; }
 DI f32x2 splat2(float x) { return (f32x2){x, x}; }
+DI void reduce8x2(float& a, float& b) {
+    float ra, rb;
+    asm volatile("s_nop 1\n\t"
+                 "v_add_f32_dpp %0, %2, %2 quad_perm:[1,0,3,2] row_mask:0xf bank_mask:0xf bound_ctrl:1\n\t"
+                 "v_add_f32_dpp %1, %3, %3 quad_perm:[1,0,3,2] row_mask:0xf bank_mask:0xf bound_ctrl:1\n\t"
+                 "s_nop 0\n\t"
+                 "v_add_f32_dpp %0, %0, %0 quad_perm:[2,3,0,1] row_mask:0xf bank_mask:0xf bound_ctrl:1\n\t"
+                 "v_add_f32_dpp %1, %1, %1 quad_perm:[2,3,0,1] row_mask:0xf bank_mask:0xf bound_ctrl:1\n\t"
+                 "s_nop 0\n\t"
+                 "v_add_f32_dpp %0, %0, %0 row_half_mirror row_mask:0xf bank_mask:0xf bound_ctrl:1\n\t"
+                 "v_add_f32_dpp %1, %1, %1 row_half_mirror row_mask:0xf bank_mask:0xf bound_ctrl:1\n\t"
+                 "s_nop 1"
+                 : "=&v"(ra), "=&v"(rb) : "v"(a), "v"(b));
+    a = ra; b = rb;
+}
 DI void scan_step(f32x2 (&S0)[4], f32x2 (&S1)[4], const ScanOps& o, LAS unsigned char* op, bool wr) {
     const f32x2 kk[4] = {lo2(o.a0), hi2(o.a0), lo2(o.a1), hi2(o.a1)};
     f32x2 p0 = S0[0] * kk[0], p1 = S1[0] * kk[0];
 #pragma unroll
     for (int q = 1; q < 4; ++q) { p0 = __builtin_elementwise_fma(S0[q], kk[q], p0); p1 = __builtin_elementwise_fma(S1[q], kk[q], p1); }
-    const float sa0 = -reduce8(p0[0] + p0[1]), sa1 = -reduce8(p1[0] + p1[1]);
+    float sa0 = p0[0] + p0[1], sa1 = p1[0] + p1[1];
+    reduce8x2(sa0, sa1);
     const f32x2 ww[4] = {lo2(o.w0), hi2(o.w0), lo2(o.w1), hi2(o.w1)};
     const f32x2 bb[4] = {lo2(o.b0), hi2(o.b0), lo2(o.b1), hi2(o.b1)};
     const f32x2 kv[4] = {lo2(o.k0), hi2(o.k0), lo2(o.k1), hi2(o.k1)};
     const f32x2 rr[4] = {lo2(o.r0), hi2(o.r0), lo2(o.r1), hi2(o.r1)};
-    const f32x2 v0 = splat2(o.v[0]), v1 = splat2(o.v[1]), s0 = splat2(sa0), s1 = splat2(sa1);
+    const f32x2 v0 = splat2(o.v[0]), v1 = splat2(o.v[1]), s0 = splat2(-sa0), s1 = splat2(-sa1);
 #pragma unroll
     for (int q = 0; q < 4; ++q) {
         const f32x2 t0 = __builtin_elementwise_fma(bb[q], s0, kv[q] * v0), t1 = __builtin_elementwise_fma(bb[q], s1, kv[q] * v1);
@@ -469,8 +520,10 @@
     f32x2 q0 = S0[0] * rr[0], q1 = S1[0] * rr[0];
 #pragma unroll
     for (int q = 1; q < 4; ++q) { q0 = __builtin_elementwise_fma(S0[q], rr[q], q0); q1 = __builtin_elementwise_fma(S1[q], rr[q], q1); }
-    const float o0 = reduce8(q0[0] + q0[1]), o1 = reduce8(q1[0] + q1[1]);
-    if (wr) *(LAS f32x2*)op = (f32x2){o0, o1};
+    float o0 = q0[0] + q0[1], o1 = q1[0] + q1[1];
+    reduce8x2(o0, o1);
+    (void)wr;
+    *(LAS f32x2*)op = (f32x2){o0, o1};
 }
 DI void scan_item(const Params& p, unsigned char* smem, int item) {
     const int b = item >> 4, h = item & 15;
@@ -698,7 +751,7 @@
     for (int v = 0; v < KPT / 8; ++v) R.v[v] = *(const u32x4*)(vs + v * 8);
 }
 template <int HD>
-DI void attn_commit(const KVRegs<HD>& R, LAS unsigned char* lds, const float* gk, int tid) {
+DI void attn_commit(const KVRegs<HD>& R, LAS unsigned char* lds, const float (&gkr)[HD / 8], int tid) {
     constexpr int EPT = HD / 8;
     const int key = tid >> 3, part = tid & 7;
     float ss = 0.f;
@@ -710,13 +763,11 @@
     const float rstd = rsqrtf(ss * (1.0f / HD) + 1e-6f);
 #pragma unroll
     for (int v = 0; v < EPT / 8; ++v) {
-        const float* gp = gk + part * EPT + v * 8;
-        const f32x4 g0 = *(const f32x4*)gp, g1 = *(const f32x4*)(gp + 4);
         u32x4 o;
-        o[0] = pack2(bflo(R.k[v][0]) * rstd * g0[0], bfhi(R.k[v][0]) * rstd * g0[1]);
-        o[1] = pack2(bflo(R.k[v][1]) * rstd * g0[2], bfhi(R.k[v][1]) * rstd * g0[3]);
-        o[2] = pack2(bflo(R.k[v][2]) * rstd * g1[0], bfhi(R.k[v][2]) * rstd * g1[1]);
-        o[3] = pack2(bflo(R.k[v][3]) * rstd * g1[2], bfhi(R.k[v][3]) * rstd * g1[3]);
+        o[0] = pack2(bflo(R.k[v][0]) * rstd * gkr[v * 8 + 0], bfhi(R.k[v][0]) * rstd * gkr[v * 8 + 1]);
+        o[1] = pack2(bflo(R.k[v][1]) * rstd * gkr[v * 8 + 2], bfhi(R.k[v][1]) * rstd * gkr[v * 8 + 3]);
+        o[2] = pack2(bflo(R.k[v][2]) * rstd * gkr[v * 8 + 4], bfhi(R.k[v][2]) * rstd * gkr[v * 8 + 5]);
+        o[3] = pack2(bflo(R.k[v][3]) * rstd * gkr[v * 8 + 6], bfhi(R.k[v][3]) * rstd * gkr[v * 8 + 7]);
         *(LAS u32x4*)(lds + AttnCfg<HD>::K_OFF + key * AttnCfg<HD>::KSTR + (part * EPT + v * 8) * 2) = o;
     }
     constexpr int TPR = 512 / HD, KPT = 64 / TPR;
@@ -736,8 +787,18 @@
 #pragma unroll
         for (int i = 0; i < 16; ++i) sc[i] = 0.f;
         const LAS unsigned char* kp = lds + AttnCfg<HD>::K_OFF + (kt * 32 + mr) * AttnCfg<HD>::KSTR + mh * 16;
-#pragma unroll
-        for (int s = 0; s < HD / 16; ++s) { if ((s & 3) == 0) __builtin_amdgcn_sched_barrier(0); const bf16x8 a = *(const LAS bf16x8*)(kp + s * 32); const bf16x8 qb = QLDS ? *(const LAS bf16x8*)(qp + s * 32) : Qf[s]; sc = MFMA32(a, qb, sc); }
+        f32x16 sc2;
+#pragma unroll
+        for (int i = 0; i < 16; ++i) sc2[i] = 0.f;
+#pragma unroll
+        for (int s = 0; s < HD / 16; s += 2) {
+            if ((s & 3) == 0) __builtin_amdgcn_sched_barrier(0);
+            const bf16x8 a0 = *(const LAS bf16x8*)(kp + s * 32), a1 = *(const LAS bf16x8*)(kp + s * 32 + 32);
+            const bf16x8 qb0 = QLDS ? *(const LAS bf16x8*)(qp + s * 32) : Qf[s], qb1 = QLDS ? *(const LAS bf16x8*)(qp + s * 32 + 32) : Qf[s + 1];
+            sc = MFMA32(a0, qb0, sc); sc2 = MFMA32(a1, qb1, sc2);
+        }
+#pragma unroll
+        for (int i = 0; i < 16; ++i) sc[i] += sc2[i];
         float mx = -1e30f;
         if (BIAS) {
             if (qk_delta >= 192) {
@@ -822,11 +883,16 @@
     const int kc0 = cgp * 4 - 8 < 0 ? 0 : cgp * 4 - 8, kc1 = cgp * 4 + 3;
     const bf16_t* kbase = PA + (size_t)b * SEQ * 3072 + 1024 + head * 128;
     const bf16_t* vbase = VT + (size_t)(head * 128) * T_TOK + (size_t)b * SEQ;
+    float gkr[16];
+    {
+#pragma unroll
+        for (int i = 0; i < 4; ++i) { const f32x4 g4 = *(const f32x4*)(p.in[I_AKG] + (tid & 7) * 16 + i * 4); gkr[4 * i] = g4[0]; gkr[4 * i + 1] = g4[1]; gkr[4 * i + 2] = g4[2]; gkr[4 * i + 3] = g4[3]; }
+    }
     KVRegs<128> R;
     attn_fetch<128>(R, kbase + (size_t)kc0 * 64 * 3072, 3072, vbase + kc0 * 64, T_TOK, tid);
     for (int kc = kc0; kc <= kc1; ++kc) {
         __syncthreads();
-        attn_commit<128>(R, lds, p.in[I_AKG], tid);
+        attn_commit<128>(R, lds, gkr, tid);
         __syncthreads();
         if (kc < kc1) attn_fetch<128>(R, kbase + (size_t)(kc + 1) * 64 * 3072, 3072, vbase + (kc + 1) * 64, T_TOK, tid);
         if (kc >= cw - 8 && kc <= cw)
@@ -867,11 +933,16 @@
     float m_run = -1e30f, l_run = 0.f;
     const bf16_t* kbase = MK + (size_t)b * NMEM * 1024 + hc * 256;
     const bf16_t* vbase = MVT + (size_t)(hc * 256) * 2048 + (size_t)b * NMEM;
+    float gkr[32];
+    {
+#pragma unroll
+        for (int i = 0; i < 8; ++i) { const f32x4 g4 = *(const f32x4*)(p.in[I_CKG] + (tid & 7) * 32 + i * 4); gkr[4 * i] = g4[0]; gkr[4 * i + 1] = g4[1]; gkr[4 * i + 2] = g4[2]; gkr[4 * i + 3] = g4[3]; }
+    }
     KVRegs<256> R;
     attn_fetch<256>(R, kbase, 1024, vbase, 2048, tid);
     for (int kc = 0; kc < 4; ++kc) {
         __syncthreads();
-        attn_commit<256>(R, lds, p.in[I_CKG], tid);
+        attn_commit<256>(R, lds, gkr, tid);
         __syncthreads();
         if (kc < 3) attn_fetch<256>(R, kbase + (size_t)(kc + 1) * 64 * 1024, 1024, vbase + (kc + 1) * 64, 2048, tid);
         attn_chunk<256, false, true>(Qd, qp, O, m_run, l_run, lds, dh * 128, mr, mh, 0);
@@ -909,7 +980,7 @@
 #endif
     if (PHMASK & 1) phase0(p, smem);
     grid.sync();
-    if (PHMASK & 2) gemm_phase<1>((LAS unsigned char*)smem, p);
+    if (PHMASK & 2) { gemm_phase<1>((LAS unsigned char*)smem, p); gemm_phase<7>((LAS unsigned char*)smem, p); }
     grid.sync();
     if (PHMASK & 4) phase2(p, smem);
     grid.sync();
```

New measurement: 1.884 ms. 1.07x faster.
